# Kernel optimization log

Hardware: AMD Instinct MI355X
Metric: run time of the kernel (lower is better)

The kernel has to match this reference:

```python
"""Hybrid bidirectional encoder trunk: DEPTH layers of a gated parallel-branch token mixer plus a squared-ReLU MLP, then a final RMSNorm.

Inputs: x (BATCH, SEQ, D_MODEL) float32 plus per-layer parameters stacked on a leading DEPTH axis.
Output: (BATCH, SEQ, D_MODEL).

Each layer:
  xn = RMSNorm(x); h = xn @ w_in  (one combined input projection, columns partitioned among all branches and the merge gates)
  A: Conformer conv module (GLU -> centred depthwise conv width 31 -> LayerNorm -> swish)
  B: bidirectional chunked gated linear attention (GLA) with low-rank per-direction forget gates
  C: windowed (+-128) grouped-query attention with per-head sink logit and partial rotary, banded blocks
  D: multi-scale centred mean pooling (2/4/8/16) minus self, per-group linear map, per-channel scale
  each branch projected to D_MODEL, merged by per-channel sigmoid gates from xn, then one output projection
  x = x + merged;  x = x + MLP(RMSNorm(x)) with squared ReLU
"""
import jax, jax.numpy as jnp
from jax import lax
import numpy as np

D_MODEL = 1024
BATCH = 2
SEQ = 8192
DEPTH = 2

N_BRANCH = 4
BRANCH_WIDTH = D_MODEL // 4
EPS = 1e-6
CONV_CH = BRANCH_WIDTH
CONV_K = 31
GLA_HEADS = 4
GLA_DV = BRANCH_WIDTH // GLA_HEADS
GLA_DK = GLA_DV // 2
GLA_RANK = 16
GLA_TAU = 16.0
GLA_CHUNK = 64
ATT_HEADS = 4
ATT_KV_HEADS = 2
ATT_HD = BRANCH_WIDTH // ATT_HEADS
ATT_GROUP = ATT_HEADS // ATT_KV_HEADS
WINDOW = 128
ATT_BLOCK = 128
ROPE_THETA = 500000.0
ROPE_DIM = ATT_HD // 4
POOL_WIDTHS = (2, 4, 8, 16)
POOL_GROUP = BRANCH_WIDTH // len(POOL_WIDTHS)
D_FF = 4 * D_MODEL

IN_SPLITS = (
    2 * CONV_CH,
    GLA_HEADS * GLA_DK,
    GLA_HEADS * GLA_DK,
    GLA_HEADS * GLA_DV,
    GLA_HEADS * GLA_DV,
    2 * GLA_RANK,
    ATT_HEADS * ATT_HD,
    ATT_KV_HEADS * ATT_HD,
    ATT_KV_HEADS * ATT_HD,
    len(POOL_WIDTHS) * POOL_GROUP,
    N_BRANCH * D_MODEL,
)
D_IN = int(sum(IN_SPLITS))
IN_OFFSETS = [int(o) for o in np.cumsum(IN_SPLITS)[:-1]]


def rms_norm(x, g):
    xf = x.astype(jnp.float32)
    y = xf * lax.rsqrt(jnp.mean(xf * xf, axis=-1, keepdims=True) + EPS)
    return (y * g.astype(jnp.float32)).astype(x.dtype)


def conv_module(glu, conv_w, conv_b, ln_g, ln_b):
    a, gate = jnp.split(glu, 2, axis=-1)
    u = a * jax.nn.sigmoid(gate)
    y = lax.conv_general_dilated(
        u, conv_w[:, None, :], window_strides=(1,),
        padding=[(CONV_K // 2, CONV_K // 2)],
        dimension_numbers=("NWC", "WIO", "NWC"),
        feature_group_count=CONV_CH) + conv_b
    yf = y.astype(jnp.float32)
    mu = jnp.mean(yf, axis=-1, keepdims=True)
    var = jnp.mean(jnp.square(yf - mu), axis=-1, keepdims=True)
    yf = (yf - mu) * lax.rsqrt(var + EPS) * ln_g.astype(jnp.float32) + ln_b.astype(jnp.float32)
    return jax.nn.silu(yf).astype(glu.dtype)


def gla_one_direction(q, k, v, logg):
    b_, t, h, dk = q.shape
    dv = v.shape[-1]
    n = t // GLA_CHUNK

    def chunks(a):
        return jnp.swapaxes(a.reshape(b_, n, GLA_CHUNK, h, a.shape[-1]), 0, 1)

    bcum = jnp.cumsum(logg.reshape(b_, n, GLA_CHUNK, h, dk), axis=2)
    bcum = jnp.swapaxes(bcum, 0, 1)
    mask = jnp.tril(jnp.ones((GLA_CHUNK, GLA_CHUNK), dtype=bool))[None, :, :, None, None]

    def step(state, inp):
        qc, kc, vc, bc = inp
        decay = jnp.exp(jnp.where(mask, bc[:, :, None] - bc[:, None, :], -jnp.inf))
        scores = jnp.einsum('bihd,bjhd,bijhd->bhij', qc, kc, decay)
        o = (jnp.einsum('bhij,bjhe->bihe', scores, vc)
             + jnp.einsum('bihd,bhde->bihe', qc * jnp.exp(bc), state))
        blast = bc[:, -1]
        state = (jnp.exp(blast)[..., None] * state
                 + jnp.einsum('bjhd,bjhe->bhde', kc * jnp.exp(blast[:, None] - bc), vc))
        return state, o

    s0 = jnp.zeros((b_, h, dk, dv), jnp.float32)
    _, o = lax.scan(step, s0, (chunks(q), chunks(k), chunks(v), bcum))
    return jnp.swapaxes(o, 0, 1).reshape(b_, t, h, dv)


def gla_branch(gq, gk, gv, gr, glr, w_up, b_up, norm_g):
    b_, t, _ = gq.shape
    f32 = jnp.float32
    q = gq.astype(f32).reshape(b_, t, GLA_HEADS, GLA_DK) * (GLA_DK ** -0.5)
    k = gk.astype(f32).reshape(b_, t, GLA_HEADS, GLA_DK)
    v = gv.astype(f32).reshape(b_, t, GLA_HEADS, GLA_DV)
    z = jnp.einsum('btsr,srk->btsk', glr.reshape(b_, t, 2, GLA_RANK), w_up) + b_up
    logg = (jax.nn.log_sigmoid(z.astype(f32)) / GLA_TAU).reshape(b_, t, 2, GLA_HEADS, GLA_DK)
    o_f = gla_one_direction(q, k, v, logg[:, :, 0])
    o_b = jnp.flip(gla_one_direction(jnp.flip(q, 1), jnp.flip(k, 1), jnp.flip(v, 1),
                                     jnp.flip(logg[:, :, 1], 1)), 1)
    o = o_f + o_b
    o = o * lax.rsqrt(jnp.mean(o * o, axis=-1, keepdims=True) + EPS)
    o = o * norm_g.astype(f32).reshape(GLA_HEADS, GLA_DV)
    o = o * jax.nn.silu(gr.astype(f32).reshape(b_, t, GLA_HEADS, GLA_DV))
    return o.reshape(b_, t, GLA_HEADS * GLA_DV).astype(gq.dtype)


def partial_rope(x, pos):
    half = ROPE_DIM // 2
    inv = 1.0 / (ROPE_THETA ** (jnp.arange(0, ROPE_DIM, 2, dtype=jnp.float32) / ROPE_DIM))
    ang = pos.astype(jnp.float32)[:, None] * inv[None, :]
    cos = jnp.cos(ang)[None, :, None, :]
    sin = jnp.sin(ang)[None, :, None, :]
    xf = x.astype(jnp.float32)
    x1, x2, rest = xf[..., :half], xf[..., half:ROPE_DIM], xf[..., ROPE_DIM:]
    return jnp.concatenate([x1 * cos - x2 * sin, x2 * cos + x1 * sin, rest], axis=-1)


def window_attention(q, k, v, sink):
    b_, t = q.shape[0], q.shape[1]
    n = t // ATT_BLOCK
    qb = q.reshape(b_, n, ATT_BLOCK, ATT_KV_HEADS, ATT_GROUP, ATT_HD)

    def key_windows(a):
        ap = jnp.pad(a, ((0, 0), (ATT_BLOCK, ATT_BLOCK), (0, 0), (0, 0)))
        ap = ap.reshape(b_, n + 2, ATT_BLOCK, ATT_KV_HEADS, ATT_HD)
        return jnp.concatenate([ap[:, :-2], ap[:, 1:-1], ap[:, 2:]], axis=2)

    kw = key_windows(k)
    vw = key_windows(v)
    s = jnp.einsum('bnqkgd,bnskd->bnkgqs', qb, kw) * (ATT_HD ** -0.5)
    qpos = jnp.arange(n)[:, None] * ATT_BLOCK + jnp.arange(ATT_BLOCK)[None, :]
    kpos = jnp.arange(n)[:, None] * ATT_BLOCK - ATT_BLOCK + jnp.arange(3 * ATT_BLOCK)[None, :]
    valid = ((kpos[:, None, :] >= 0) & (kpos[:, None, :] < t)
             & (jnp.abs(qpos[:, :, None] - kpos[:, None, :]) <= WINDOW))
    s = jnp.where(valid[None, :, None, None], s, -jnp.inf)
    sk = sink.astype(jnp.float32).reshape(1, 1, ATT_KV_HEADS, ATT_GROUP, 1, 1)
    m = jnp.maximum(jnp.max(s, axis=-1, keepdims=True), sk)
    p = jnp.exp(s - m)
    denom = jnp.sum(p, axis=-1, keepdims=True) + jnp.exp(sk - m)
    o = jnp.einsum('bnkgqs,bnskd->bnqkgd', p / denom, vw)
    return o.reshape(b_, t, ATT_HEADS * ATT_HD)


def attention_branch(aq, ak, av, sink):
    b_, t, _ = aq.shape
    pos = jnp.arange(t)
    q = partial_rope(aq.reshape(b_, t, ATT_HEADS, ATT_HD), pos)
    k = partial_rope(ak.reshape(b_, t, ATT_KV_HEADS, ATT_HD), pos)
    v = av.astype(jnp.float32).reshape(b_, t, ATT_KV_HEADS, ATT_HD)
    return window_attention(q, k, v, sink).astype(aq.dtype)


def pool_branch(u, pool_w, pool_scale):
    b_, t, c = u.shape
    uf = u.astype(jnp.float32)
    cs = jnp.concatenate([jnp.zeros((b_, 1, c), jnp.float32), jnp.cumsum(uf, axis=1)], axis=1)
    pos = jnp.arange(t)
    outs = []
    for g, w in enumerate(POOL_WIDTHS):
        sl = slice(g * POOL_GROUP, (g + 1) * POOL_GROUP)
        lo = jnp.clip(pos - w // 2, 0, t)
        hi = jnp.clip(pos + w // 2, 0, t)
        csg = cs[:, :, sl]
        mean = (jnp.take(csg, hi, axis=1) - jnp.take(csg, lo, axis=1)) / (hi - lo).astype(jnp.float32)[None, :, None]
        outs.append(mean - uf[:, :, sl])
    d = jnp.stack(outs, axis=2)
    y = jnp.einsum('btgc,gcd->btgd', d, pool_w.astype(jnp.float32)).reshape(b_, t, c)
    return (y * pool_scale.astype(jnp.float32)).astype(u.dtype)


def mixer(xn, w_in, conv_w, conv_b, conv_ln_g, conv_ln_b, gla_w_up, gla_b_up, gla_norm_g,
          attn_sink, pool_w, pool_scale, w_branch, w_out):
    b_, t, _ = xn.shape
    h = xn @ w_in
    glu, gq, gk, gv, gr, glr, aq, ak, av, pin, gate = jnp.split(h, IN_OFFSETS, axis=-1)
    ya = conv_module(glu, conv_w, conv_b, conv_ln_g, conv_ln_b)
    yb = gla_branch(gq, gk, gv, gr, glr, gla_w_up, gla_b_up, gla_norm_g)
    yc = attention_branch(aq, ak, av, attn_sink)
    yd = pool_branch(pin, pool_w, pool_scale)
    ys = jnp.stack([ya, yb, yc, yd], axis=2)
    proj = jnp.einsum('btnc,ncd->btnd', ys, w_branch)
    g = jax.nn.sigmoid(gate.reshape(b_, t, N_BRANCH, D_MODEL))
    merged = jnp.sum(g * proj, axis=2)
    return merged @ w_out


def setup_inputs(seed: int = 0) -> dict:
    key = jax.random.key(seed)
    ks = jax.random.split(key, 19)
    nrm = jax.random.normal
    f32 = jnp.float32
    L = DEPTH
    return {
        "x": nrm(ks[0], (BATCH, SEQ, D_MODEL), f32),
        "norm_mix_g": 1.0 + 0.02 * nrm(ks[1], (L, D_MODEL), f32),
        "w_in": nrm(ks[2], (L, D_MODEL, D_IN), f32) * D_MODEL ** -0.5,
        "conv_w": nrm(ks[3], (L, CONV_K, CONV_CH), f32) * CONV_K ** -0.5,
        "conv_b": 0.02 * nrm(ks[4], (L, CONV_CH), f32),
        "conv_ln_g": 1.0 + 0.02 * nrm(ks[5], (L, CONV_CH), f32),
        "conv_ln_b": 0.02 * nrm(ks[6], (L, CONV_CH), f32),
        "gla_w_up": nrm(ks[7], (L, 2, GLA_RANK, GLA_HEADS * GLA_DK), f32) * GLA_RANK ** -0.5,
        "gla_b_up": 0.01 * nrm(ks[8], (L, 2, GLA_HEADS * GLA_DK), f32),
        "gla_norm_g": 1.0 + 0.02 * nrm(ks[9], (L, GLA_HEADS * GLA_DV), f32),
        "attn_sink": 0.5 * nrm(ks[10], (L, ATT_HEADS), f32),
        "pool_w": nrm(ks[11], (L, len(POOL_WIDTHS), POOL_GROUP, POOL_GROUP), f32) * POOL_GROUP ** -0.5,
        "pool_scale": 1.0 + 0.02 * nrm(ks[12], (L, BRANCH_WIDTH), f32),
        "w_branch": nrm(ks[13], (L, N_BRANCH, BRANCH_WIDTH, D_MODEL), f32) * BRANCH_WIDTH ** -0.5,
        "w_out": nrm(ks[14], (L, D_MODEL, D_MODEL), f32) * D_MODEL ** -0.5,
        "norm_ffn_g": 1.0 + 0.02 * nrm(ks[15], (L, D_MODEL), f32),
        "w_ffn_up": nrm(ks[16], (L, D_MODEL, D_FF), f32) * D_MODEL ** -0.5,
        "w_ffn_down": nrm(ks[17], (L, D_FF, D_MODEL), f32) * D_FF ** -0.5,
        "final_norm_g": 1.0 + 0.02 * nrm(ks[18], (D_MODEL,), f32),
    }


def reference(x, norm_mix_g, w_in, conv_w, conv_b, conv_ln_g, conv_ln_b, gla_w_up, gla_b_up,
              gla_norm_g, attn_sink, pool_w, pool_scale, w_branch, w_out, norm_ffn_g,
              w_ffn_up, w_ffn_down, final_norm_g):
    for l in range(DEPTH):
        xn = rms_norm(x, norm_mix_g[l])
        x = x + mixer(xn, w_in[l], conv_w[l], conv_b[l], conv_ln_g[l], conv_ln_b[l],
                      gla_w_up[l], gla_b_up[l], gla_norm_g[l], attn_sink[l],
                      pool_w[l], pool_scale[l], w_branch[l], w_out[l])
        hn = rms_norm(x, norm_ffn_g[l])
        x = x + jnp.square(jax.nn.relu(hn @ w_ffn_up[l])) @ w_ffn_down[l]
    return rms_norm(x, final_norm_g)
```

## Files before the change

kernel.hip:

```cpp
#ifndef CPU_EMU
#include <hip/hip_runtime.h>
#include <cstdio>
#include <cstdint>
#endif
#ifndef SEQ_T
#define SEQ_T 8192
#endif
#ifndef PH_MASK
#define PH_MASK 0xffff
#endif
#ifndef REP_ITEM
#define REP_ITEM -1
#endif
#ifndef REP_KIND
#define REP_KIND -1
#endif
#ifndef N_LAUNCH_MODE
#define N_LAUNCH_MODE 1
#endif

typedef unsigned short bf16_t;
typedef short bf16x8 __attribute__((ext_vector_type(8)));
typedef short s16x4 __attribute__((ext_vector_type(4)));
typedef float f32x4 __attribute__((ext_vector_type(4)));
typedef float f32x16 __attribute__((ext_vector_type(16)));
typedef unsigned u32x4 __attribute__((ext_vector_type(4)));
typedef unsigned u32x2 __attribute__((ext_vector_type(2)));
#ifdef CPU_EMU
#define DEVI static inline
#define DEVM inline
DEVI float ex2(float x) { return exp2f(x); }
DEVI float lg2(float x) { return log2f(x); }
DEVI float rcpf_(float x) { return 1.0f / x; }
DEVI float rsqf_(float x) { return 1.0f / sqrtf(x); }
DEVI f32x16 mfma32(bf16x8 a, bf16x8 b, f32x16 c) { return emu_mfma32(a, b, c); }
DEVI void wave_sync() { emu_wave->bar.wait(); }
DEVI int rfl(int x) { return x; }
#else
#define DEVI __device__ __forceinline__
#define DEVM __device__ __forceinline__
DEVI float ex2(float x) { return __builtin_amdgcn_exp2f(x); }
DEVI float lg2(float x) { return __builtin_amdgcn_logf(x); }
DEVI float rcpf_(float x) { return __builtin_amdgcn_rcpf(x); }
DEVI float rsqf_(float x) { return __builtin_amdgcn_rsqf(x); }
DEVI f32x16 mfma32(bf16x8 a, bf16x8 b, f32x16 c) { return __builtin_amdgcn_mfma_f32_32x32x16_bf16(a, b, c, 0, 0, 0); }
DEVI void wave_sync() { asm volatile("s_waitcnt lgkmcnt(0)" ::: "memory"); }
DEVI int rfl(int x) { return __builtin_amdgcn_readfirstlane(x); }
#endif
#ifdef CPU_EMU
DEVI int launder_tid() { return (int)threadIdx.x; }
#else
DEVI int launder_tid() { int t = threadIdx.x; asm volatile("" : "+v"(t)); return t; }
#endif
DEVI unsigned f2bf(float f) { unsigned u = __builtin_bit_cast(unsigned, f); return (u + 0x7fffu + ((u >> 16) & 1u)) >> 16; }
DEVI unsigned pk2(float lo, float hi) { return f2bf(lo) | (f2bf(hi) << 16); }
DEVI float bf2f(unsigned h) { return __builtin_bit_cast(float, h << 16); }
DEVI float bflo(unsigned w) { return __builtin_bit_cast(float, w << 16); }
DEVI float bfhi(unsigned w) { return __builtin_bit_cast(float, w & 0xffff0000u); }
constexpr float LOG2E = 1.4426950408889634f, LN2 = 0.6931471805599453f;
DEVI float sigmoidf_(float x) { return rcpf_(1.0f + ex2(-x * LOG2E)); }
DEVI float siluf_(float x) { return x * sigmoidf_(x); }
DEVI float logsigf_(float z) { const float a = fabsf(z); return fminf(z, 0.f) - LN2 * lg2(1.0f + ex2(-a * LOG2E)); }
DEVI float wave_sum(float v) {
#pragma unroll
    for (int o = 1; o < 64; o <<= 1) v += __shfl_xor(v, o);
    return v;
}

constexpr int BATCH = 2, SEQ = SEQ_T, M = BATCH * SEQ, D = 1024, DFF = 4096, NLAYER = 2;
constexpr int DIN_SRC = 6176;
constexpr int NHB = 2304, NGATE = 4096, NIN = NHB + NGATE;
constexpr int C_GLUA = 0, C_GLUG = 256, C_GQ = 512, C_GK = 640, C_GV = 768, C_GR = 1024, C_Z = 1280, C_AQ = 1536, C_AK = 1792, C_AV = 1920, C_PIN = 2048;
constexpr int SRC_GLR = 1280;
constexpr int NCH = SEQ / 64;
constexpr int NAB = SEQ / 128;
constexpr float EPS = 1e-6f;
constexpr int NTHREADS = 512, NWAVES = 8;
enum { I_X = 0, I_NMG, I_WIN, I_CW, I_CB, I_CLG, I_CLB, I_WUP, I_BUP, I_GNG, I_SINK, I_PW, I_PS, I_WBR, I_WOUT, I_NFG, I_WFU, I_WFD, I_FNG, N_INPUTS };
constexpr size_t al256(size_t x) { return (x + 255) & ~(size_t)255; }
constexpr size_t OFF_CTL = 0, CTL_BYTES = 1u << 20;
constexpr size_t SZ_WIN = (size_t)NIN * D * 2, SZ_WBR = (size_t)4 * D * 256 * 2, SZ_WOUT = (size_t)D * D * 2, SZ_WUP = (size_t)DFF * D * 2, SZ_WDN = (size_t)D * DFF * 2;
constexpr size_t OFF_WIN = OFF_CTL + CTL_BYTES, OFF_WBR = OFF_WIN + SZ_WIN, OFF_WOUT = OFF_WBR + SZ_WBR, OFF_WUP = OFF_WOUT + SZ_WOUT, OFF_WDN = OFF_WUP + SZ_WUP;
constexpr size_t OFF_ROPE = OFF_WDN + SZ_WDN, SZ_ROPE = al256((size_t)SEQ * 8 * 8);
constexpr size_t OFF_PWT = OFF_ROPE + SZ_ROPE, SZ_PWT = 4 * 64 * 64 * 2;
constexpr size_t OFF_XN = OFF_PWT + SZ_PWT, SZ_ACT = al256((size_t)M * D * 2);
constexpr size_t OFF_Y = OFF_XN + SZ_ACT;
constexpr size_t OFF_BIG = OFF_Y + SZ_ACT;
constexpr size_t OFF_HB = OFF_BIG, SZ_HB = al256((size_t)M * NHB * 2);
constexpr size_t OFF_GU = OFF_HB + SZ_HB, SZ_GU = al256((size_t)BATCH * 4 * 2 * NCH * 2048 * 4);
constexpr size_t OFF_GD = OFF_GU + SZ_GU, SZ_GD = al256((size_t)BATCH * 4 * 2 * NCH * 32 * 4);
constexpr size_t OFF_G = OFF_BIG, SZ_G = al256((size_t)M * NGATE * 2);
constexpr size_t OFF_UP = OFF_BIG;
constexpr size_t WS_END = OFF_BIG + (SZ_G > SZ_HB + SZ_GU + SZ_GD ? SZ_G : SZ_HB + SZ_GU + SZ_GD);
static_assert(WS_END <= 268435456, "workspace map exceeds 256 MiB");

struct Args { const float* in[N_INPUTS]; float* out; unsigned char* ws; int ph_lo, ph_hi; };

enum { PH_WCONV = 0, PH_NORM1, PH_GEMM_IN, PH_MIX1, PH_MIX2, PH_MIX3, PH_GEMM_G, PH_GEMM_M, PH_GEMM_O, PH_NORM2, PH_GEMM_U, PH_GEMM_D, PH_PER_LAYER };
constexpr int PH_FINAL = NLAYER * PH_PER_LAYER, N_PHASES = PH_FINAL + 1;

DEVI void transpose_item(const float* W, int ldw, int K, bf16_t* WT, int k0, int src_n0, int dst_n0, float* scr, int lane) {
#pragma unroll 8
    for (int i = 0; i < 32; ++i) { const int kk = 2 * i + (lane >> 5); scr[kk * 33 + (lane & 31)] = W[(size_t)(k0 + kk) * ldw + src_n0 + (lane & 31)]; }
    wave_sync();
    const int c = lane & 7;
#pragma unroll
    for (int j = 0; j < 4; ++j) { const int n = (lane >> 3) + 8 * j; const float* s = scr + (8 * c) * 33 + n;
        u32x4 o; o.x = pk2(s[0 * 33], s[1 * 33]); o.y = pk2(s[2 * 33], s[3 * 33]); o.z = pk2(s[4 * 33], s[5 * 33]); o.w = pk2(s[6 * 33], s[7 * 33]);
        *(u32x4*)(WT + (size_t)(dst_n0 + n) * K + k0 + 8 * c) = o; }
    wave_sync();
}
DEVI void zfold_item(const float* Win, const float* wup, bf16_t* WT, int k0, int zc0  , float* scr, int lane) {
    const int s = zc0 >> 7, kc = (zc0 & 127) + (lane & 31);
    float wu[16];
#pragma unroll
    for (int r = 0; r < 16; ++r) wu[r] = wup[(s * 16 + r) * 128 + kc];
    for (int i = 0; i < 32; ++i) { const int kk = 2 * i + (lane >> 5); const float* g = Win + (size_t)(k0 + kk) * DIN_SRC + SRC_GLR + s * 16; float a = 0.f;
#pragma unroll
        for (int r = 0; r < 16; ++r) a += g[r] * wu[r];
        scr[kk * 33 + (lane & 31)] = a; }
    wave_sync();
    const int c = lane & 7;
#pragma unroll
    for (int j = 0; j < 4; ++j) { const int n = (lane >> 3) + 8 * j; const float* sp = scr + (8 * c) * 33 + n;
        u32x4 o; o.x = pk2(sp[0 * 33], sp[1 * 33]); o.y = pk2(sp[2 * 33], sp[3 * 33]); o.z = pk2(sp[4 * 33], sp[5 * 33]); o.w = pk2(sp[6 * 33], sp[7 * 33]);
        *(u32x4*)(WT + (size_t)(C_Z + zc0 + n) * D + k0 + 8 * c) = o; }
    wave_sync();
}
DEVI void rope_entry(int pos, int i, float& c, float& s) {
    const double inv[8] = {1.0, 0.19392274474868576, 0.03760603093086393, 0.007292664737217109, 0.001414213562373095, 0.0002742481756762073, 5.318295896944988e-05, 1.031338537721246e-05};
    double iv = inv[0];
#pragma unroll
    for (int k = 1; k < 8; ++k) iv = (i == k) ? inv[k] : iv;
    double rev = (double)pos * iv * 0.15915494309189535; rev -= __builtin_rint(rev);
    double q4 = rev * 4.0; const double qn = __builtin_rint(q4); const double t = (q4 - qn) * 1.5707963267948966;
    const double t2 = t * t;
    double sp = t * (1.0 + t2 * (-1.0 / 6 + t2 * (1.0 / 120 + t2 * (-1.0 / 5040 + t2 * (1.0 / 362880 + t2 * (-1.0 / 39916800 + t2 * (1.0 / 6227020800.0)))))));
    double cp = 1.0 + t2 * (-0.5 + t2 * (1.0 / 24 + t2 * (-1.0 / 720 + t2 * (1.0 / 40320 + t2 * (-1.0 / 3628800 + t2 * (1.0 / 479001600.0))))));
    const int qi = ((int)qn) & 3;
    const double cs = (qi == 0) ? cp : (qi == 1) ? -sp : (qi == 2) ? -cp : sp;
    const double sn = (qi == 0) ? sp : (qi == 1) ? cp : (qi == 2) ? -sp : -cp;
    c = (float)cs; s = (float)sn;
}
DEVI void phase_wconv(const Args& a, unsigned char* lds, int layer) {
    const int tid = launder_tid(), lane = tid & 63, wave = rfl(tid >> 6);
    float* scr = (float*)(lds + wave * 8448);
    const int gw = blockIdx.x * NWAVES + wave, NGW = gridDim.x * NWAVES;
    const float* Win = a.in[I_WIN] + (size_t)layer * D * DIN_SRC; const float* wup = a.in[I_WUP] + (size_t)layer * 2 * 16 * 128;
    const float* Wbr = a.in[I_WBR] + (size_t)layer * 4 * 256 * D; const float* Wout = a.in[I_WOUT] + (size_t)layer * D * D;
    const float* Wfu = a.in[I_WFU] + (size_t)layer * D * DFF; const float* Wfd = a.in[I_WFD] + (size_t)layer * DFF * D;
    bf16_t* WIN_T = (bf16_t*)(a.ws + OFF_WIN); bf16_t* WBR_T = (bf16_t*)(a.ws + OFF_WBR); bf16_t* WOUT_T = (bf16_t*)(a.ws + OFF_WOUT);
    bf16_t* WUP_T = (bf16_t*)(a.ws + OFF_WUP); bf16_t* WDN_T = (bf16_t*)(a.ws + OFF_WDN);
    constexpr int I_IN = (D / 64) * (NIN / 32), I_BR = 4 * (256 / 64) * (D / 32), I_OUT = (D / 64) * (D / 32), I_UP = (D / 64) * (DFF / 32), I_DN = (DFF / 64) * (D / 32);
    constexpr int NITEMS = I_IN + I_BR + I_OUT + I_UP + I_DN;
    for (int it = gw; it < NITEMS; it += NGW) {
        int r = it;
        if (r < I_IN) { const int nblk = NIN / 32, kb = r / nblk, nb = r % nblk, n0 = nb * 32;
            if (n0 >= C_Z && n0 < C_AQ) zfold_item(Win, wup, WIN_T, kb * 64, n0 - C_Z, scr, lane);
            else transpose_item(Win, DIN_SRC, D, WIN_T, kb * 64, n0 < C_Z ? n0 : n0 - 224, n0, scr, lane);
            continue; } r -= I_IN;
        if (r < I_BR) { const int br = r / (I_BR / 4), q = r % (I_BR / 4), nblk = D / 32, kb = q / nblk, nb = q % nblk;
            transpose_item(Wbr + (size_t)br * 256 * D, D, 256, WBR_T + (size_t)br * D * 256, kb * 64, nb * 32, nb * 32, scr, lane); continue; } r -= I_BR;
        if (r < I_OUT) { const int nblk = D / 32, kb = r / nblk, nb = r % nblk; transpose_item(Wout, D, D, WOUT_T, kb * 64, nb * 32, nb * 32, scr, lane); continue; } r -= I_OUT;
        if (r < I_UP) { const int nblk = DFF / 32, kb = r / nblk, nb = r % nblk; transpose_item(Wfu, DFF, D, WUP_T, kb * 64, nb * 32, nb * 32, scr, lane); continue; } r -= I_UP;
        { const int nblk = D / 32, kb = r / nblk, nb = r % nblk; transpose_item(Wfd, D, DFF, WDN_T, kb * 64, nb * 32, nb * 32, scr, lane); }
    }
    { bf16_t* PWT = (bf16_t*)(a.ws + OFF_PWT); const float* pw = a.in[I_PW] + (size_t)layer * 4 * 64 * 64;
      for (int e = blockIdx.x * NTHREADS + tid; e < 4 * 64 * 64; e += gridDim.x * NTHREADS) { const int g = e >> 12, ee = (e >> 6) & 63, c = e & 63; PWT[e] = (bf16_t)f2bf(pw[(g * 64 + c) * 64 + ee]); } }
    if (layer == 0) { float* rope = (float*)(a.ws + OFF_ROPE);
        for (int e = blockIdx.x * NTHREADS + tid; e < SEQ * 8; e += gridDim.x * NTHREADS) { float c, s; rope_entry(e >> 3, e & 7, c, s); rope[2 * e] = c; rope[2 * e + 1] = s; } }
}

DEVI void phase_rmsnorm_bf16(const float* x, const float* g, bf16_t* out) {
    const int tid = launder_tid(), lane = tid & 63, wave = rfl(tid >> 6);
    const int gw = blockIdx.x * NWAVES + wave, NGW = gridDim.x * NWAVES;
    f32x4 gv[4];
#pragma unroll
    for (int j = 0; j < 4; ++j) gv[j] = *(const f32x4*)(g + 4 * lane + 256 * j);
    for (int m = gw; m < M; m += NGW) {
        const f32x4* xr = (const f32x4*)(x + (size_t)m * D) + lane; f32x4 v[4]; float s = 0.f;
#pragma unroll
        for (int j = 0; j < 4; ++j) { v[j] = xr[64 * j]; s += (v[j].x * v[j].x + v[j].y * v[j].y) + (v[j].z * v[j].z + v[j].w * v[j].w); }
        const float rstd = rsqf_(wave_sum(s) * (1.f / D) + EPS);
        u32x2* o8 = (u32x2*)(out + (size_t)m * D) + lane;
#pragma unroll
        for (int j = 0; j < 4; ++j) { u32x2 w; w.x = pk2(v[j].x * rstd * gv[j].x, v[j].y * rstd * gv[j].y); w.y = pk2(v[j].z * rstd * gv[j].z, v[j].w * rstd * gv[j].w); o8[64 * j] = w; }
    }
}
DEVI void phase_rmsnorm_f32_inplace(float* x, const float* g) {
    const int tid = launder_tid(), lane = tid & 63, wave = rfl(tid >> 6);
    const int gw = blockIdx.x * NWAVES + wave, NGW = gridDim.x * NWAVES;
    f32x4 gv[4];
#pragma unroll
    for (int j = 0; j < 4; ++j) gv[j] = *(const f32x4*)(g + 4 * lane + 256 * j);
    for (int m = gw; m < M; m += NGW) {
        f32x4* xr = (f32x4*)(x + (size_t)m * D) + lane; f32x4 v[4]; float s = 0.f;
#pragma unroll
        for (int j = 0; j < 4; ++j) { v[j] = xr[64 * j]; s += (v[j].x * v[j].x + v[j].y * v[j].y) + (v[j].z * v[j].z + v[j].w * v[j].w); }
        const float rstd = rsqf_(wave_sum(s) * (1.f / D) + EPS);
#pragma unroll
        for (int j = 0; j < 4; ++j) xr[64 * j] = v[j] * rstd * gv[j];
    }
}

DEVI void conv_item(const Args& a, unsigned char* lds, int layer, int item) {
    const int tid = launder_tid(), lane = tid & 63, wave = rfl(tid >> 6), c = tid & 255, hf = tid >> 8;
    const int b = item / (SEQ / 32), t0 = (item % (SEQ / 32)) * 32;
    const bf16_t* HB = (const bf16_t*)(a.ws + OFF_HB); bf16_t* Y = (bf16_t*)(a.ws + OFF_Y);
    float* u = (float*)lds; float* y = u + 62 * 256;
    for (int e = tid; e < 62 * 32; e += NTHREADS) { const int r = e >> 5, c8 = e & 31, t = t0 - 15 + r; f32x4 o0 = {}, o1 = {};
        if (t >= 0 && t < SEQ) { const bf16_t* hp = HB + (size_t)(b * SEQ + t) * NHB + c8 * 8; const u32x4 av = *(const u32x4*)(hp + C_GLUA), gv = *(const u32x4*)(hp + C_GLUG);
            o0 = (f32x4){bflo(av.x) * sigmoidf_(bflo(gv.x)), bfhi(av.x) * sigmoidf_(bfhi(gv.x)), bflo(av.y) * sigmoidf_(bflo(gv.y)), bfhi(av.y) * sigmoidf_(bfhi(gv.y))};
            o1 = (f32x4){bflo(av.z) * sigmoidf_(bflo(gv.z)), bfhi(av.z) * sigmoidf_(bfhi(gv.z)), bflo(av.w) * sigmoidf_(bflo(gv.w)), bfhi(av.w) * sigmoidf_(bfhi(gv.w))}; }
        *(f32x4*)(u + r * 256 + c8 * 8) = o0; *(f32x4*)(u + r * 256 + c8 * 8 + 4) = o1; }
    float w[31];
    const float* cw = a.in[I_CW] + (size_t)layer * 31 * 256;
#pragma unroll
    for (int k = 0; k < 31; ++k) w[k] = cw[k * 256 + c];
    const float bias = a.in[I_CB][layer * 256 + c];
    __syncthreads();
    { float acc[16];
#pragma unroll
      for (int i = 0; i < 16; ++i) acc[i] = bias;
      const float* up = u + hf * 16 * 256 + c;
#pragma unroll
      for (int r = 0; r < 46; ++r) { const float v = up[r * 256];
#pragma unroll
          for (int i = 0; i < 16; ++i) if (r - i >= 0 && r - i <= 30) acc[i] += v * w[r - i]; }
#pragma unroll
      for (int i = 0; i < 16; ++i) y[(hf * 16 + i) * 256 + c] = acc[i]; }
    __syncthreads();
    const f32x4 lg = *(const f32x4*)(a.in[I_CLG] + layer * 256 + 4 * lane), lb = *(const f32x4*)(a.in[I_CLB] + layer * 256 + 4 * lane);
#pragma unroll
    for (int i = 0; i < 4; ++i) { const int tt = wave * 4 + i; f32x4 v = *(const f32x4*)(y + tt * 256 + 4 * lane);
        const float mu = wave_sum((v.x + v.y) + (v.z + v.w)) * (1.f / 256); v = v - mu;
        const float var = wave_sum((v.x * v.x + v.y * v.y) + (v.z * v.z + v.w * v.w)) * (1.f / 256); const float rstd = rsqf_(var + EPS);
        v = v * rstd * lg + lb;
        u32x2 o; o.x = pk2(siluf_(v.x), siluf_(v.y)); o.y = pk2(siluf_(v.z), siluf_(v.w));
        *(u32x2*)(Y + (size_t)(b * SEQ + t0 + tt) * D + 0 + 4 * lane) = o; }
    __syncthreads();
}
constexpr int PD_LD = 264;
DEVI void pool_item(const Args& a, unsigned char* lds, int layer, int item) {
    const int tid = launder_tid(), lane = tid & 63, wave = rfl(tid >> 6), c = tid & 255, hf = tid >> 8;
    const int b = item / (SEQ / 32), t0 = (item % (SEQ / 32)) * 32;
    const bf16_t* HB = (const bf16_t*)(a.ws + OFF_HB); bf16_t* Y = (bf16_t*)(a.ws + OFF_Y);
    float* u = (float*)lds; bf16_t* ds = (bf16_t*)(u + 48 * 256);
    for (int e = tid; e < 48 * 32; e += NTHREADS) { const int r = e >> 5, c8 = e & 31, t = t0 - 8 + r; f32x4 o0 = {}, o1 = {};
        if (t >= 0 && t < SEQ) { const u32x4 v = *(const u32x4*)(HB + (size_t)(b * SEQ + t) * NHB + C_PIN + c8 * 8);
            o0 = (f32x4){bflo(v.x), bfhi(v.x), bflo(v.y), bfhi(v.y)}; o1 = (f32x4){bflo(v.z), bfhi(v.z), bflo(v.w), bfhi(v.w)}; }
        *(f32x4*)(u + r * 256 + c8 * 8) = o0; *(f32x4*)(u + r * 256 + c8 * 8 + 4) = o1; }
    __syncthreads();
    { const int gg = c >> 6, hw = 1 << gg;
      for (int i = 0; i < 16; ++i) { const int tt = hf * 16 + i, t = t0 + tt; const int lo = (t - hw) < 0 ? 0 : (t - hw), hi = (t + hw) > SEQ ? SEQ : (t + hw);
          float s = 0.f; for (int p = lo; p < hi; ++p) s += u[(p - t0 + 8) * 256 + c];
          ds[tt * PD_LD + c] = (bf16_t)f2bf(s / (float)(hi - lo) - u[(tt + 8) * 256 + c]); } }
    __syncthreads();
    { const int g = wave >> 1, et = wave & 1, r32 = lane & 31, hi = lane >> 5; const bf16_t* PWT = (const bf16_t*)(a.ws + OFF_PWT);
      f32x16 acc = {};
#pragma unroll
      for (int ks = 0; ks < 4; ++ks) { const bf16x8 af = *(const bf16x8*)(PWT + (size_t)(g * 64 + et * 32 + r32) * 64 + ks * 16 + hi * 8), bfr = *(const bf16x8*)(ds + r32 * PD_LD + g * 64 + ks * 16 + hi * 8); acc = mfma32(af, bfr, acc); }
      const float* psp = a.in[I_PS] + layer * 256 + g * 64 + et * 32 + 4 * hi; bf16_t* yp = Y + (size_t)(b * SEQ + t0 + r32) * D + 768 + g * 64 + et * 32 + 4 * hi;
#pragma unroll
      for (int g4 = 0; g4 < 4; ++g4) { const f32x4 ps = *(const f32x4*)(psp + 8 * g4); u32x2 w; w.x = pk2(acc[4 * g4] * ps[0], acc[4 * g4 + 1] * ps[1]); w.y = pk2(acc[4 * g4 + 2] * ps[2], acc[4 * g4 + 3] * ps[3]); *(u32x2*)(yp + 8 * g4) = w; } }
    __syncthreads();
}
DEVI int crow(int r, int hi) { return (r & 3) + 8 * (r >> 2) + 4 * hi; }
constexpr int KS_LD = 72, VT_LD = 388;
DEVI void attn_item(const Args& a, unsigned char* lds, int layer, int item) {
    const int tid = launder_tid(), lane = tid & 63, wave = rfl(tid >> 6);
    const int b = item / (2 * NAB), kv = (item / NAB) & 1, n = item % NAB;
    const bf16_t* HB = (const bf16_t*)(a.ws + OFF_HB); bf16_t* Y = (bf16_t*)(a.ws + OFF_Y); const float* rope = (const float*)(a.ws + OFF_ROPE);
    bf16_t* Ks = (bf16_t*)lds; bf16_t* Vt = Ks + 384 * KS_LD;
    const int kbase = n * 128 - 128;
    for (int e = tid; e < 384 * 8; e += NTHREADS) { const int wr = e >> 3, c8 = e & 7, kpos = kbase + wr;
        u32x4 kw = (u32x4){0u, 0u, 0u, 0u}, vw = (u32x4){0u, 0u, 0u, 0u};
        if (kpos >= 0 && kpos < SEQ) { const bf16_t* hp = HB + (size_t)(b * SEQ + kpos) * NHB;
            kw = *(const u32x4*)(hp + C_AK + kv * 64 + c8 * 8); vw = *(const u32x4*)(hp + C_AV + kv * 64 + c8 * 8);
            if (c8 < 2) { const u32x4 pw = *(const u32x4*)(hp + C_AK + kv * 64 + (c8 ^ 1) * 8); const float sg = c8 ? 1.f : -1.f; const float* rp = rope + (size_t)kpos * 16;
                float o[8];
#pragma unroll
                for (int j = 0; j < 4; ++j) { const float m0 = bflo(kw[j]), m1 = bfhi(kw[j]), p0 = bflo(pw[j]), p1 = bfhi(pw[j]);
                    o[2 * j] = m0 * rp[4 * j] + sg * p0 * rp[4 * j + 1]; o[2 * j + 1] = m1 * rp[4 * j + 2] + sg * p1 * rp[4 * j + 3]; }
                kw = (u32x4){pk2(o[0], o[1]), pk2(o[2], o[3]), pk2(o[4], o[5]), pk2(o[6], o[7])}; } }
        *(u32x4*)(Ks + wr * KS_LD + c8 * 8) = kw;
#pragma unroll
        for (int j = 0; j < 4; ++j) { Vt[(c8 * 8 + 2 * j) * VT_LD + wr] = (bf16_t)(vw[j] & 0xffffu); Vt[(c8 * 8 + 2 * j + 1) * VT_LD + wr] = (bf16_t)(vw[j] >> 16); } }
    const int g = wave >> 2, hq = kv * 2 + g, q0l = (wave & 3) * 32, ql = lane & 31, hi = lane >> 5, qpos = n * 128 + q0l + ql;
    bf16x8 qf[4];
    { const bf16_t* qp = HB + (size_t)(b * SEQ + qpos) * NHB + C_AQ + hq * 64 + hi * 8; const float* rp = rope + (size_t)qpos * 16; const float sg = hi ? 1.f : -1.f;
#pragma unroll
      for (int ds = 0; ds < 4; ++ds) { const u32x4 w = *(const u32x4*)(qp + ds * 16); float v[8];
#pragma unroll
          for (int j = 0; j < 4; ++j) { v[2 * j] = bflo(w[j]); v[2 * j + 1] = bfhi(w[j]); }
          if (ds == 0) {
#pragma unroll
              for (int j = 0; j < 8; ++j) { const float p = __shfl_xor(v[j], 32); v[j] = v[j] * rp[2 * j] + sg * p * rp[2 * j + 1]; } }
          u32x4 o = (u32x4){pk2(v[0] * 0.125f, v[1] * 0.125f), pk2(v[2] * 0.125f, v[3] * 0.125f), pk2(v[4] * 0.125f, v[5] * 0.125f), pk2(v[6] * 0.125f, v[7] * 0.125f)};
          qf[ds] = __builtin_bit_cast(bf16x8, o); } }
    __syncthreads();
    float m2 = a.in[I_SINK][layer * 4 + hq] * LOG2E, l_own = hi ? 0.f : 1.f;
    f32x16 o0 = {}, o1 = {};
    for (int kt = 0; kt < 9; ++kt) {
        const int wb = q0l + 32 * kt, kpos0 = kbase + wb;
        if (kpos0 < 0 || kpos0 >= SEQ) continue;
        f32x16 s = {};
#pragma unroll
        for (int ds = 0; ds < 4; ++ds) { const bf16x8 kf = *(const bf16x8*)(Ks + (wb + ql) * KS_LD + ds * 16 + hi * 8); s = mfma32(kf, qf[ds], s); }
        float mt = -INFINITY;
#pragma unroll
        for (int r = 0; r < 16; ++r) { const int kin = crow(r, hi); float v = s[r] * LOG2E;
            if (kt == 0 && kin < ql) v = -INFINITY;
            if (kt == 8 && kin > ql) v = -INFINITY;
            s[r] = v; mt = fmaxf(mt, v); }
        mt = fmaxf(mt, __shfl_xor(mt, 32));
        const float mn = fmaxf(m2, mt), alpha = ex2(m2 - mn); m2 = mn;
        float ps = 0.f;
#pragma unroll
        for (int r = 0; r < 16; ++r) { s[r] = ex2(s[r] - mn); ps += s[r]; }
        l_own = l_own * alpha + ps;
#pragma unroll
        for (int r = 0; r < 16; ++r) { o0[r] *= alpha; o1[r] *= alpha; }
        bf16x8 pb[2];
#pragma unroll
        for (int sI = 0; sI < 2; ++sI) { u32x4 w = (u32x4){pk2(s[8 * sI + 0], s[8 * sI + 1]), pk2(s[8 * sI + 2], s[8 * sI + 3]), pk2(s[8 * sI + 4], s[8 * sI + 5]), pk2(s[8 * sI + 6], s[8 * sI + 7])}; pb[sI] = __builtin_bit_cast(bf16x8, w); }
#pragma unroll
        for (int sI = 0; sI < 2; ++sI) {
            const bf16_t* v0 = Vt + (size_t)ql * VT_LD + wb + 16 * sI + 4 * hi;
            const s16x4 a0 = *(const s16x4*)(v0), a1 = *(const s16x4*)(v0 + 8), c0 = *(const s16x4*)(v0 + 32 * VT_LD), c1 = *(const s16x4*)(v0 + 32 * VT_LD + 8);
            o0 = mfma32((bf16x8){a0[0], a0[1], a0[2], a0[3], a1[0], a1[1], a1[2], a1[3]}, pb[sI], o0);
            o1 = mfma32((bf16x8){c0[0], c0[1], c0[2], c0[3], c1[0], c1[1], c1[2], c1[3]}, pb[sI], o1); }
    }
    const float linv = 1.0f / (l_own + __shfl_xor(l_own, 32));
    bf16_t* yp = Y + (size_t)(b * SEQ + qpos) * D + 512 + hq * 64 + 4 * hi;
#pragma unroll
    for (int g4 = 0; g4 < 4; ++g4) {
        u32x2 w0, w1; w0.x = pk2(o0[4 * g4] * linv, o0[4 * g4 + 1] * linv); w0.y = pk2(o0[4 * g4 + 2] * linv, o0[4 * g4 + 3] * linv);
        w1.x = pk2(o1[4 * g4] * linv, o1[4 * g4 + 1] * linv); w1.y = pk2(o1[4 * g4 + 2] * linv, o1[4 * g4 + 3] * linv);
        *(u32x2*)(yp + 8 * g4) = w0; *(u32x2*)(yp + 32 + 8 * g4) = w1; }
    __syncthreads();
}
DEVI void gla_prep(const Args& a, int layer, const bf16_t* hrow0, int h, int t, bool act, float* tot4  , float (&bcum)[16], float& total) {
    const int d = t & 31, dir = (t >> 5) & 1, seg = t >> 6;
    const float bu = a.in[I_BUP][(size_t)layer * 256 + dir * 128 + h * 32 + d];
    float lg[16];
    const bf16_t* zp = hrow0 + (size_t)(seg * 16) * NHB + C_Z + dir * 128 + h * 32 + d;
#pragma unroll
    for (int jj = 0; jj < 16; ++jj) lg[jj] = act ? logsigf_(bf2f(zp[(size_t)jj * NHB]) + bu) * (1.f / 16.f) : 0.f;
    float acc = 0.f;
    if (dir == 0) {
#pragma unroll
        for (int jj = 0; jj < 16; ++jj) { acc += lg[jj]; bcum[jj] = acc; } }
    else {
#pragma unroll
        for (int jj = 15; jj >= 0; --jj) { acc += lg[jj]; bcum[jj] = acc; } }
    tot4[seg * 64 + dir * 32 + d] = acc;
    __syncthreads();
    const float t0 = tot4[dir * 32 + d], t1 = tot4[64 + dir * 32 + d], t2 = tot4[128 + dir * 32 + d], t3 = tot4[192 + dir * 32 + d];
    total = (t0 + t1) + (t2 + t3);
    float off;
    if (dir == 0) off = (seg > 0 ? t0 : 0.f) + (seg > 1 ? t1 : 0.f) + (seg > 2 ? t2 : 0.f);
    else off = (seg < 3 ? t3 : 0.f) + (seg < 2 ? t2 : 0.f) + (seg < 1 ? t1 : 0.f);
#pragma unroll
    for (int jj = 0; jj < 16; ++jj) bcum[jj] += off;
}
constexpr int GVT_LD = 72, GQ_LD = 40;
DEVI void gla_stage_vt(const bf16_t* hrow0, int h, int t, bool act, bf16_t* Vt) {
    for (int e8 = t; e8 < 512; e8 += 256) { const int j = e8 >> 3, c8 = e8 & 7;
        u32x4 vw = (u32x4){0u, 0u, 0u, 0u}; if (act) vw = *(const u32x4*)(hrow0 + (size_t)j * NHB + C_GV + h * 64 + c8 * 8);
#pragma unroll
        for (int q = 0; q < 4; ++q) { Vt[(c8 * 8 + 2 * q) * GVT_LD + j] = (bf16_t)(vw[q] & 0xffffu); Vt[(c8 * 8 + 2 * q + 1) * GVT_LD + j] = (bf16_t)(vw[q] >> 16); } }
}
constexpr int GX_HALF = 9216 + 9216 + 1024;
DEVI void gla_x_pair(const Args& a, unsigned char* lds, int layer, int pair) {
    const int tid = launder_tid(), lane = tid & 63, wave = rfl(tid >> 6), hf = wave >> 2, t = tid & 255, w4 = wave & 3;
    constexpr int N_GX = BATCH * NCH * 4;
    const int item = pair * 2 + hf; const bool act = item < N_GX; const int it_ = act ? item : 0;
    const int h = it_ & 3, c = (it_ >> 2) % NCH, b = it_ / (4 * NCH);
    const bf16_t* hrow0 = (const bf16_t*)(a.ws + OFF_HB) + (size_t)(b * SEQ + c * 64) * NHB;
    unsigned char* base = lds + hf * GX_HALF;
    bf16_t* Kht = (bf16_t*)base; bf16_t* Vt = (bf16_t*)(base + 9216); float* tot4 = (float*)(base + 18432);
    float bc[16], total;
    gla_stage_vt(hrow0, h, t, act, Vt);
    gla_prep(a, layer, hrow0, h, t, act, tot4, bc, total);
    { const int d = t & 31, dir = (t >> 5) & 1, seg = t >> 6;
      const bf16_t* kp = hrow0 + (size_t)(seg * 16) * NHB + C_GK + h * 32 + d; unsigned w[8];
#pragma unroll
      for (int q = 0; q < 8; ++q) { const float k0 = act ? bf2f(kp[(size_t)(2 * q) * NHB]) : 0.f, k1 = act ? bf2f(kp[(size_t)(2 * q + 1) * NHB]) : 0.f;
          w[q] = pk2(k0 * ex2((total - bc[2 * q]) * LOG2E), k1 * ex2((total - bc[2 * q + 1]) * LOG2E)); }
      u32x4* dst = (u32x4*)(Kht + (dir * 32 + d) * GVT_LD + seg * 16); dst[0] = (u32x4){w[0], w[1], w[2], w[3]}; dst[1] = (u32x4){w[4], w[5], w[6], w[7]};
      if (seg == 0 && act) ((float*)(a.ws + OFF_GD))[((size_t)((b * 4 + h) * 2 + dir) * NCH + c) * 32 + d] = ex2(total * LOG2E); }
    __syncthreads();
    { const int et = w4 & 1, dir = w4 >> 1, r32 = lane & 31, hi = lane >> 5; f32x16 u = {};
#pragma unroll
      for (int ks = 0; ks < 4; ++ks) { const bf16x8 af = *(const bf16x8*)(Vt + (et * 32 + r32) * GVT_LD + ks * 16 + hi * 8), bfr = *(const bf16x8*)(Kht + (dir * 32 + r32) * GVT_LD + ks * 16 + hi * 8); u = mfma32(af, bfr, u); }
      if (act) { float* gu = (float*)(a.ws + OFF_GU) + ((size_t)((b * 4 + h) * 2 + dir) * NCH + c) * 2048;
#pragma unroll
          for (int r = 0; r < 16; ++r) gu[(et * 32 + crow(r, hi)) * 32 + r32] = u[r]; } }
    __syncthreads();
}
DEVI void gla_scan(const Args& a) {
    float* GU = (float*)(a.ws + OFF_GU); const float* GD = (const float*)(a.ws + OFF_GD);
    constexpr int TOTAL = BATCH * 4 * 2 * 2048, UNR = (NCH % 16 == 0) ? 16 : 4;
    const int tid = launder_tid(); if (tid >= 128) return;
    for (int eid = blockIdx.x * 128 + tid; eid < TOTAL; eid += gridDim.x * 128) {
        const int seq = eid >> 11, de = eid & 2047, d = de & 31, dir = seq & 1; float S = 0.f;
        for (int s0 = 0; s0 < NCH; s0 += UNR) { float u[UNR], dc[UNR];
#pragma unroll
            for (int k = 0; k < UNR; ++k) { const int c = dir ? NCH - 1 - (s0 + k) : s0 + k; u[k] = GU[((size_t)seq * NCH + c) * 2048 + de]; dc[k] = GD[((size_t)seq * NCH + c) * 32 + d]; }
#pragma unroll
            for (int k = 0; k < UNR; ++k) { const int c = dir ? NCH - 1 - (s0 + k) : s0 + k; GU[((size_t)seq * NCH + c) * 2048 + de] = S; S = dc[k] * S + u[k]; } }
    }
}
constexpr int GZ_HALF = 10240 + 10240 + 9216 + 10240 + 1024 + 512;
DEVI void gla_z_pair(const Args& a, unsigned char* lds, int layer, int pair) {
    const int tid = launder_tid(), lane = tid & 63, wave = rfl(tid >> 6), hf = wave >> 2, t = tid & 255, w4 = wave & 3;
    constexpr int N_GZ = BATCH * NCH * 4;
    const int item = pair * 2 + hf; const bool act = item < N_GZ; const int it_ = act ? item : 0;
    const int h = it_ & 3, c = (it_ >> 2) % NCH, b = it_ / (4 * NCH);
    const bf16_t* hrow0 = (const bf16_t*)(a.ws + OFF_HB) + (size_t)(b * SEQ + c * 64) * NHB;
    unsigned char* base = lds + hf * GZ_HALF;
    bf16_t* Qs = (bf16_t*)base; bf16_t* Ks = (bf16_t*)(base + 10240); bf16_t* Vt = (bf16_t*)(base + 20480); bf16_t* St = (bf16_t*)(base + 29696);
    float* tot4 = (float*)(base + 39936); float* rsum = (float*)(base + 40960);
    float bc[16], total;
    gla_stage_vt(hrow0, h, t, act, Vt);
    { const float* GU = (const float*)(a.ws + OFF_GU);
      for (int e4 = t; e4 < 1024; e4 += 256) { const int dir = e4 >> 9, ed = (e4 & 511) * 4, e = ed >> 5, d0 = ed & 31;
          f32x4 s = {}; if (act) s = *(const f32x4*)(GU + ((size_t)((b * 4 + h) * 2 + dir) * NCH + c) * 2048 + ed);
          u32x2 w; w.x = pk2(s[0], s[1]); w.y = pk2(s[2], s[3]); *(u32x2*)(St + (dir * 64 + e) * GQ_LD + d0) = w; } }
    gla_prep(a, layer, hrow0, h, t, act, tot4, bc, total);
    { const int d = t & 31, dir = (t >> 5) & 1, seg = t >> 6;
      const bf16_t* qp = hrow0 + (size_t)(seg * 16) * NHB + C_GQ + h * 32 + d; const bf16_t* kp = qp + (C_GK - C_GQ);
#pragma unroll
      for (int jj = 0; jj < 16; ++jj) { const float q = act ? bf2f(qp[(size_t)jj * NHB]) * 0.17677669529663687f : 0.f, k = act ? bf2f(kp[(size_t)jj * NHB]) : 0.f; const float bb = bc[jj] * LOG2E;
          Qs[(dir * 64 + seg * 16 + jj) * GQ_LD + d] = (bf16_t)f2bf(q * ex2(bb)); Ks[(dir * 64 + seg * 16 + jj) * GQ_LD + d] = (bf16_t)f2bf(k * ex2(-bb)); } }
    __syncthreads();
    const int itl = w4 & 1, et = w4 >> 1, r32 = lane & 31, hi = lane >> 5;
    bf16x8 qf[2][2];
#pragma unroll
    for (int dir = 0; dir < 2; ++dir)
#pragma unroll
        for (int ks = 0; ks < 2; ++ks) qf[dir][ks] = *(const bf16x8*)(Qs + (dir * 64 + itl * 32 + r32) * GQ_LD + ks * 16 + hi * 8);
    f32x16 o = {};
#pragma unroll
    for (int jt = 0; jt < 2; ++jt) {
        f32x16 xa = {};
        if (jt == itl) { f32x16 xf = {}, xb = {};
#pragma unroll
            for (int ks = 0; ks < 2; ++ks) { xf = mfma32(*(const bf16x8*)(Ks + (jt * 32 + r32) * GQ_LD + ks * 16 + hi * 8), qf[0][ks], xf);
                                             xb = mfma32(*(const bf16x8*)(Ks + (64 + jt * 32 + r32) * GQ_LD + ks * 16 + hi * 8), qf[1][ks], xb); }
#pragma unroll
            for (int r = 0; r < 16; ++r) { const int jl = crow(r, hi); xa[r] = (jl <= r32 ? xf[r] : 0.f) + (jl >= r32 ? xb[r] : 0.f); } }
        else { const int dir = jt < itl ? 0 : 1;
#pragma unroll
            for (int ks = 0; ks < 2; ++ks) xa = mfma32(*(const bf16x8*)(Ks + (dir * 64 + jt * 32 + r32) * GQ_LD + ks * 16 + hi * 8), qf[dir][ks], xa); }
#pragma unroll
        for (int s = 0; s < 2; ++s) { const u32x4 w = (u32x4){pk2(xa[8 * s + 0], xa[8 * s + 1]), pk2(xa[8 * s + 2], xa[8 * s + 3]), pk2(xa[8 * s + 4], xa[8 * s + 5]), pk2(xa[8 * s + 6], xa[8 * s + 7])};
            const bf16_t* vp = Vt + (et * 32 + r32) * GVT_LD + jt * 32 + 16 * s + 4 * hi; const s16x4 a0 = *(const s16x4*)vp, a1 = *(const s16x4*)(vp + 8);
            o = mfma32((bf16x8){a0[0], a0[1], a0[2], a0[3], a1[0], a1[1], a1[2], a1[3]}, __builtin_bit_cast(bf16x8, w), o); } }
#pragma unroll
    for (int dir = 0; dir < 2; ++dir)
#pragma unroll
        for (int ks = 0; ks < 2; ++ks) o = mfma32(*(const bf16x8*)(St + (dir * 64 + et * 32 + r32) * GQ_LD + ks * 16 + hi * 8), qf[dir][ks], o);
    float ss = 0.f;
#pragma unroll
    for (int r = 0; r < 16; ++r) ss += o[r] * o[r];
    ss += __shfl_xor(ss, 32);
    if (hi == 0) rsum[et * 64 + itl * 32 + r32] = ss;
    __syncthreads();
    if (act) { const int il = itl * 32 + r32; const float rstd = rsqf_((rsum[il] + rsum[64 + il]) * (1.f / 64.f) + EPS);
        const bf16_t* grp = hrow0 + (size_t)il * NHB + C_GR + h * 64 + et * 32 + 4 * hi; const float* ngp = a.in[I_GNG] + layer * 256 + h * 64 + et * 32 + 4 * hi;
        bf16_t* yp = (bf16_t*)(a.ws + OFF_Y) + (size_t)(b * SEQ + c * 64 + il) * D + 256 + h * 64 + et * 32 + 4 * hi;
#pragma unroll
        for (int g4 = 0; g4 < 4; ++g4) { const u32x2 gw = *(const u32x2*)(grp + 8 * g4); const f32x4 ng = *(const f32x4*)(ngp + 8 * g4);
            u32x2 w; w.x = pk2(o[4 * g4] * rstd * ng[0] * siluf_(bflo(gw.x)), o[4 * g4 + 1] * rstd * ng[1] * siluf_(bfhi(gw.x)));
            w.y = pk2(o[4 * g4 + 2] * rstd * ng[2] * siluf_(bflo(gw.y)), o[4 * g4 + 3] * rstd * ng[3] * siluf_(bfhi(gw.y)));
            *(u32x2*)(yp + 8 * g4) = w; } }
    __syncthreads();
}
DEVI void phase_mix1(const Args& a, unsigned char* lds, int layer) {
    constexpr int N_ATT = BATCH * 2 * NAB, N_CONV = BATCH * (SEQ / 32), N_POOL = N_CONV, N_GXP = BATCH * NCH * 4 / 2, N_ALL = N_ATT + N_CONV + N_POOL + N_GXP;
    for (int it = blockIdx.x; it < N_ALL; it += gridDim.x) { int r = it;
        if (r < N_ATT) { for (int q_ = 0; q_ < (REP_ITEM == 0 ? 2 : 1); ++q_) attn_item(a, lds, layer, r); continue; } r -= N_ATT;
        if (r < N_CONV) { for (int q_ = 0; q_ < (REP_ITEM == 1 ? 2 : 1); ++q_) conv_item(a, lds, layer, r); continue; } r -= N_CONV;
        if (r < N_POOL) { for (int q_ = 0; q_ < (REP_ITEM == 2 ? 2 : 1); ++q_) pool_item(a, lds, layer, r); continue; } r -= N_POOL;
        for (int q_ = 0; q_ < (REP_ITEM == 3 ? 2 : 1); ++q_) gla_x_pair(a, lds, layer, r); }
}
DEVI void phase_mix3(const Args& a, unsigned char* lds, int layer) {
    constexpr int N_GZP = BATCH * NCH * 4 / 2;
    for (int it = blockIdx.x; it < N_GZP; it += gridDim.x) for (int q_ = 0; q_ < (REP_ITEM == 4 ? 2 : 1); ++q_) gla_z_pair(a, lds, layer, it);
}

namespace pg8 {
constexpr int BM = 256, BK = 64, HALF = 128, HTB = HALF * BK * 2, STAGE_BYTES = 8 * HTB, NXCD = 8, WGM = 8;
DEVI int lds_byte(int r, int c) { const int st = (r >> 4) * 2 + (c >> 5), rr = r & 15, cc = c & 31, ob = rr * 64 + cc * 2; return st * 1024 + (ob ^ (((ob >> 9) & 1) << 5)); }
DEVI void stage_rc(int b, int& R, int& C) { const int st = b / 1024, sb = b % 1024, swz = sb ^ (((sb >> 9) & 1) << 5); R = (st >> 1) * 16 + swz / 64; C = (st & 1) * 32 + (swz % 64) / 2; }
DEVI int perm32(int rho) { const int n = rho >> 4, i = rho & 15; return 8 * (i >> 2) + 4 * n + (i & 3); }
struct Unit { int pm, pn, br; };
struct Gemm { const bf16_t* A; const bf16_t* Bt; int K, lda, ldb; size_t a_br, b_br; };
struct StaticOrder {
    int nM, nN, nwg, G, c;
    DEVM void init(int Mr, int N, int G_, int c_) { nM = Mr / BM; nN = N / BM; nwg = nM * nN; G = G_; c = c_; }
    DEVM bool tile(long L, Unit& u) const {
        if (L >= nwg) return false;
        int wgid = (int)L; { const int q = nwg / NXCD, r = nwg % NXCD, xcd = wgid % NXCD, off = wgid / NXCD; wgid = (xcd < r ? xcd * (q + 1) : r * (q + 1) + (xcd - r) * q) + off; }
        const int nig = WGM * nN, gid = wgid / nig, fm = gid * WGM, gsz = (nM - fm) < WGM ? (nM - fm) : WGM;
        u.pm = fm + ((wgid % nig) % gsz); u.pn = (wgid % nig) / gsz; u.br = 0; return true;
    }
    DEVM bool next(int i, Unit& u) const { return tile((long)i * G + c, u); }
};
struct BranchOrder : StaticOrder {
    DEVM bool next(int i, Unit& u) const { if (!tile((long)(i >> 2) * G + c, u)) return false; u.br = i & 3; return true; }
};
template <int ACT  > struct EpiBf16 {
    static constexpr bool PERM = true;
    bf16_t* O; int ldc;
    DEVM void operator()(const f32x4 (&acc)[2][2][4][2], const Unit& u, int wr, int wc, int fr, int fq) const {
        const int row0 = u.pm * BM + wr * 64 + fr, col0 = u.pn * BM + wc * 32 + 8 * fq;
#pragma unroll
        for (int ai = 0; ai < 2; ++ai)
#pragma unroll
            for (int m = 0; m < 4; ++m) { bf16_t* rowp = O + (size_t)(row0 + ai * HALF + m * 16) * ldc + col0;
#pragma unroll
                for (int bj = 0; bj < 2; ++bj) { f32x4 v0 = acc[ai][bj][m][0], v1 = acc[ai][bj][m][1];
                    if (ACT == 1) {
#pragma unroll
                        for (int q = 0; q < 4; ++q) { v0[q] = sigmoidf_(v0[q]); v1[q] = sigmoidf_(v1[q]); } }
                    if (ACT == 2) {
#pragma unroll
                        for (int q = 0; q < 4; ++q) { const float r0 = fmaxf(v0[q], 0.f), r1 = fmaxf(v1[q], 0.f); v0[q] = r0 * r0; v1[q] = r1 * r1; } }
                    u32x4 w; w.x = pk2(v0[0], v0[1]); w.y = pk2(v0[2], v0[3]); w.z = pk2(v1[0], v1[1]); w.w = pk2(v1[2], v1[3]);
                    *(u32x4*)(rowp + bj * HALF) = w; } }
    }
};
struct EpiMerge {
    static constexpr bool PERM = true;
    bf16_t* O; const bf16_t* G;
    DEVM void operator()(const f32x4 (&acc)[2][2][4][2], const Unit& u, int wr, int wc, int fr, int fq) const {
        const int row0 = u.pm * BM + wr * 64 + fr, col0 = u.pn * BM + wc * 32 + 8 * fq;
#pragma unroll
        for (int ai = 0; ai < 2; ++ai)
#pragma unroll
            for (int m = 0; m < 4; ++m) { const size_t row = (size_t)(row0 + ai * HALF + m * 16); bf16_t* rowp = O + row * D + col0; const bf16_t* gp = G + row * NGATE + u.br * D + col0;
#pragma unroll
                for (int bj = 0; bj < 2; ++bj) { const f32x4 v0 = acc[ai][bj][m][0], v1 = acc[ai][bj][m][1];
                    const u32x4 gw = *(const u32x4*)(gp + bj * HALF);
                    float o[8] = {v0[0] * bflo(gw.x), v0[1] * bfhi(gw.x), v0[2] * bflo(gw.y), v0[3] * bfhi(gw.y), v1[0] * bflo(gw.z), v1[1] * bfhi(gw.z), v1[2] * bflo(gw.w), v1[3] * bfhi(gw.w)};
                    if (u.br != 0) { const u32x4 pw = *(const u32x4*)(rowp + bj * HALF);
                        o[0] += bflo(pw.x); o[1] += bfhi(pw.x); o[2] += bflo(pw.y); o[3] += bfhi(pw.y); o[4] += bflo(pw.z); o[5] += bfhi(pw.z); o[6] += bflo(pw.w); o[7] += bfhi(pw.w); }
                    u32x4 w; w.x = pk2(o[0], o[1]); w.y = pk2(o[2], o[3]); w.z = pk2(o[4], o[5]); w.w = pk2(o[6], o[7]);
                    *(u32x4*)(rowp + bj * HALF) = w; }
#ifndef CPU_EMU
                asm volatile("" ::: "memory");
#endif
            }
    }
};
struct EpiResF32 {
    static constexpr bool PERM = false;
    const float* base; float* out;
    DEVM void operator()(const f32x4 (&acc)[2][2][4][2], const Unit& u, int wr, int wc, int fr, int fq) const {
        const int row0 = u.pm * BM + wr * 64 + fr, col0 = u.pn * BM + wc * 32 + 4 * fq;
#pragma unroll
        for (int ai = 0; ai < 2; ++ai)
#pragma unroll
            for (int m = 0; m < 4; ++m) { const size_t off = (size_t)(row0 + ai * HALF + m * 16) * D + col0;
#pragma unroll
                for (int bj = 0; bj < 2; ++bj)
#pragma unroll
                    for (int n = 0; n < 2; ++n) { const f32x4 bs = *(const f32x4*)(base + off + bj * HALF + n * 16); *(f32x4*)(out + off + bj * HALF + n * 16) = bs + acc[ai][bj][m][n]; } }
    }
};
#ifndef CPU_EMU
#define PG8_LAS __attribute__((address_space(3)))
template <class Epi, class Sched, bool ALIGN_EPI = true>
__device__ __forceinline__ void gemm_phase(PG8_LAS unsigned char* lds, const Gemm g, const Sched& S, const Epi& E) {
    int tid_ = threadIdx.x; asm volatile("" : "+v"(tid_));
    const int tid = tid_, wid = __builtin_amdgcn_readfirstlane(tid >> 6), lane = tid & 63, wr = wid >> 2, wc = wid & 3, fr = lane & 15, fq = lane >> 4;
    const int K = g.K, nt = K / BK;
    unsigned voffA[2], voffB[2];
#pragma unroll
    for (int i = 0; i < 2; ++i) { int R, C; stage_rc(tid * 16 + i * 8192, R, C); const int Rb = Epi::PERM ? ((R & ~31) + perm32(R & 31)) : R;
        voffA[i] = (unsigned)(R * g.lda + C) * 2u; voffB[i] = (unsigned)(Rb * g.ldb + C) * 2u; }
    const size_t kstep = (size_t)(BK * 2);
    const size_t hstepA = (size_t)HALF * g.lda * 2, hstepB = (size_t)HALF * g.ldb * 2;
    const size_t tstepA = 2 * hstepA, tstepB = 2 * hstepB;
    const unsigned ldsw = (unsigned)wid * 1024u;
    const int aoff = lds_byte(wr * 64 + fr, fq * 8), boff = lds_byte(wc * 32 + fr, fq * 8);
#define PG8_SA(b, h) (((b) * 2 + (h)) * HTB)
#define PG8_SB(b, h) ((4 + (b) * 2 + (h)) * HTB)
#define PG8_STAGE(bufoff, gbase, voff) do { _Pragma("unroll") for (int _i = 0; _i < 2; ++_i) \
        __builtin_amdgcn_global_load_lds((const unsigned*)((const char*)(gbase) + (voff)[_i]), (PG8_LAS unsigned*)(lds + (bufoff) + ldsw + _i * 8192), 16, 0, 0); } while (0)
#define PG8_LDA(dst, b, h) do { _Pragma("unroll") for (int m = 0; m < 4; ++m) _Pragma("unroll") for (int k = 0; k < 2; ++k) dst[m][k] = *(const PG8_LAS bf16x8*)(lds + PG8_SA(b, h) + aoff + m * 2048 + k * 1024); } while (0)
#define PG8_LDB(dst, b, h) do { _Pragma("unroll") for (int n = 0; n < 2; ++n) _Pragma("unroll") for (int k = 0; k < 2; ++k) dst[n][k] = *(const PG8_LAS bf16x8*)(lds + PG8_SB(b, h) + boff + n * 2048 + k * 1024); } while (0)
#define PG8_MMA(ai, bj, At, Bt) do { __builtin_amdgcn_s_setprio(1); _Pragma("unroll") for (int m = 0; m < 4; ++m) _Pragma("unroll") for (int n = 0; n < 2; ++n) _Pragma("unroll") for (int k = 0; k < 2; ++k) \
        acc[ai][bj][m][n] = __builtin_amdgcn_mfma_f32_16x16x32_bf16(Bt[n][k], At[m][k], acc[ai][bj][m][n], 0, 0, 0); __builtin_amdgcn_s_setprio(0); } while (0)
#define PG8_WAIT_V(n) asm volatile("s_waitcnt vmcnt(" #n ")" ::: "memory")
#define PG8_WAIT_L(n) asm volatile("s_waitcnt lgkmcnt(" #n ")" ::: "memory")
#define PG8_BAR __builtin_amdgcn_s_barrier()
#define PG8_SCHED __builtin_amdgcn_sched_barrier(0)
#define PG8_ABASE(u) ((const char*)(g.A + (size_t)(u).br * g.a_br) + (size_t)(u).pm * tstepA)
#define PG8_BBASE(u) ((const char*)(g.Bt + (size_t)(u).br * g.b_br) + (size_t)(u).pn * tstepB)
    Unit cur, nxt; int ui = 0;
    if (!S.next(0, cur)) return;
    f32x4 acc[2][2][4][2];
#pragma unroll
    for (int a = 0; a < 2; ++a)
#pragma unroll
        for (int b = 0; b < 2; ++b)
#pragma unroll
            for (int m = 0; m < 4; ++m)
#pragma unroll
                for (int n = 0; n < 2; ++n) acc[a][b][m][n] = (f32x4){0.f, 0.f, 0.f, 0.f};
    bf16x8 At[4][2], B0[2][2], B1[2][2];
    const char* cA = PG8_ABASE(cur); const char* cB = PG8_BBASE(cur);
    PG8_STAGE(PG8_SB(0, 0), cB, voffB); PG8_STAGE(PG8_SB(0, 1), cB + hstepB, voffB); PG8_STAGE(PG8_SA(0, 0), cA, voffA); PG8_STAGE(PG8_SA(0, 1), cA + hstepA, voffA);
    if (wr == 1) PG8_BAR;
    PG8_WAIT_V(2); PG8_BAR;
    PG8_STAGE(PG8_SB(1, 0), cB + kstep, voffB); PG8_STAGE(PG8_SA(1, 0), cA + kstep, voffA); PG8_STAGE(PG8_SB(1, 1), cB + hstepB + kstep, voffB);
    PG8_WAIT_V(6); PG8_BAR;
    for (;;) {
        const bool has_next = S.next(ui + 1, nxt);
        const char* nA = has_next ? PG8_ABASE(nxt) : cA; const char* nB = has_next ? PG8_BBASE(nxt) : cB;
#pragma nounroll
        for (int t = 0; t < nt; t += 2) {
            const bool last = (t == nt - 2);
            const char* a1 = cA + (size_t)(t + 1) * kstep;
            const char* a2 = last ? nA : cA + (size_t)(t + 2) * kstep; const char* b2 = last ? nB : cB + (size_t)(t + 2) * kstep;
            const char* a3 = a2 + kstep; const char* b3 = b2 + kstep;
            PG8_LDB(B0, 0, 0); PG8_LDB(B1, 0, 1); PG8_SCHED; PG8_LDA(At, 0, 0); PG8_STAGE(PG8_SA(1, 1), a1 + hstepA, voffA);
            PG8_WAIT_V(8); PG8_WAIT_L(0); PG8_BAR; PG8_MMA(0, 0, At, B0); PG8_MMA(0, 1, At, B1); PG8_BAR; PG8_SCHED;
            PG8_LDA(At, 0, 1); PG8_STAGE(PG8_SB(0, 0), b2, voffB); PG8_STAGE(PG8_SB(0, 1), b2 + hstepB, voffB); PG8_STAGE(PG8_SA(0, 0), a2, voffA);
            PG8_WAIT_V(8); PG8_WAIT_L(0); PG8_BAR; PG8_MMA(1, 0, At, B0); PG8_MMA(1, 1, At, B1); PG8_BAR; PG8_SCHED;
            PG8_LDB(B0, 1, 0); PG8_LDB(B1, 1, 1); PG8_SCHED; PG8_LDA(At, 1, 0); PG8_STAGE(PG8_SA(0, 1), a2 + hstepA, voffA);
            PG8_WAIT_V(8); PG8_WAIT_L(0); PG8_BAR; PG8_MMA(0, 0, At, B0); PG8_MMA(0, 1, At, B1); PG8_BAR; PG8_SCHED;
            PG8_LDA(At, 1, 1); PG8_STAGE(PG8_SB(1, 0), b3, voffB); PG8_STAGE(PG8_SB(1, 1), b3 + hstepB, voffB); PG8_STAGE(PG8_SA(1, 0), a3, voffA);
            PG8_WAIT_V(8); PG8_WAIT_L(0); PG8_BAR; PG8_MMA(1, 0, At, B0); PG8_MMA(1, 1, At, B1); PG8_BAR; PG8_SCHED;
        }
        if constexpr (ALIGN_EPI) { if (wr == 0) PG8_BAR; }
        E(acc, cur, wr, wc, fr, fq);
        if (!has_next) break;
#pragma unroll
        for (int a = 0; a < 2; ++a)
#pragma unroll
            for (int b = 0; b < 2; ++b)
#pragma unroll
                for (int m = 0; m < 4; ++m)
#pragma unroll
                    for (int n = 0; n < 2; ++n) acc[a][b][m][n] = (f32x4){0.f, 0.f, 0.f, 0.f};
        cur = nxt; cA = nA; cB = nB; ++ui;
        if constexpr (ALIGN_EPI) { if (wr == 1) PG8_BAR; }
    }
    PG8_WAIT_V(0);
    if constexpr (!ALIGN_EPI) { if (wr == 0) PG8_BAR; }
    PG8_BAR;
#undef PG8_SA
#undef PG8_SB
#undef PG8_STAGE
#undef PG8_LDA
#undef PG8_LDB
#undef PG8_MMA
#undef PG8_WAIT_V
#undef PG8_WAIT_L
#undef PG8_BAR
#undef PG8_SCHED
#undef PG8_ABASE
#undef PG8_BBASE
}
#endif
}

#ifndef CPU_EMU
#define LAS __attribute__((address_space(3)))
#define XB_TMO      128
#define XB_XCNT(j)  (256  + 64 * (j))
#define XB_XSUB(j)  (1280 + 64 * (j))
#define XB_XGEN(j)  (2304 + 64 * (j))
#define XB_TOP      3328
#define XB_TOPGEN   3392
#define XCD_BAR_WORDS 3456
#define XB_SPIN_CAP (1u << 20)
__device__ __forceinline__ unsigned xb_ld(unsigned* p)              { return __hip_atomic_load(p, __ATOMIC_RELAXED, __HIP_MEMORY_SCOPE_AGENT); }
__device__ __forceinline__ unsigned xb_add(unsigned* p, unsigned v) { return __hip_atomic_fetch_add(p, v, __ATOMIC_RELAXED, __HIP_MEMORY_SCOPE_AGENT); }
__device__ __forceinline__ unsigned xb_xcc_id() { return (unsigned)__builtin_amdgcn_s_getreg((3 << 11) | 20) & 0xFu; }
#define XB_SPIN(cond, bar) do { unsigned _sp = 0; while (cond) { __builtin_amdgcn_s_sleep(1); \
    if ((++_sp & 255u) == 0u) { if (xb_ld(&(bar)[XB_TMO])) break; if (_sp > XB_SPIN_CAP) { atomicAdd(&(bar)[XB_TMO], 1u); break; } } } } while (0)
struct XcdBarrier { unsigned* bar; unsigned x; volatile LAS unsigned* st; };
__device__ __forceinline__ XcdBarrier xcd_barrier_post(unsigned* bar, volatile LAS unsigned* st) {
    XcdBarrier b; b.bar = bar; b.x = xb_xcc_id(); b.st = st;
    if (threadIdx.x == 0) (void)xb_add(&bar[XB_XCNT(b.x)], 1u);
    return b;
}
__device__ __forceinline__ void xcd_barrier_complete(unsigned* bar, unsigned x, unsigned& nloc, unsigned& nx) {
    const unsigned G = gridDim.x * gridDim.y * gridDim.z;
    unsigned sum, cnt, mine, sp = 0u;
    for (;;) {
        sum = 0u; cnt = 0u; mine = 0u;
#pragma unroll
        for (unsigned j = 0; j < 16; ++j) { const unsigned c = xb_ld(&bar[XB_XCNT(j)]); sum += c; cnt += (c > 0u) ? 1u : 0u; mine = (j == x) ? c : mine; }
        if (sum == G) break;
        __builtin_amdgcn_s_sleep(1);
        if ((++sp & 255u) == 0u) { if (xb_ld(&bar[XB_TMO])) break; if (sp > XB_SPIN_CAP) { atomicAdd(&bar[XB_TMO], 1u); break; } }
    }
    nloc = mine > 0u ? mine : 1u; nx = cnt > 0u ? cnt : 1u;
}
__device__ __forceinline__ void xcd_barrier(const XcdBarrier& b) {
    asm volatile("s_waitcnt vmcnt(0)" ::: "memory");
    __syncthreads();
    if (threadIdx.x == 0) {
        unsigned* bar = b.bar;
        __builtin_amdgcn_s_waitcnt(0);
        unsigned nloc = b.st[0], nx = b.st[1];
        if (nloc == 0u) { xcd_barrier_complete(bar, b.x, nloc, nx); b.st[0] = nloc; b.st[1] = nx; }
        const unsigned old = xb_add(&bar[XB_XSUB(b.x)], 1u);
        const unsigned gen = old / nloc;
        if (old + 1u == (gen + 1u) * nloc) {
            __builtin_amdgcn_fence(__ATOMIC_RELEASE, "agent");
            asm volatile("s_waitcnt vmcnt(0)" ::: "memory");
            const unsigned og = xb_add(&bar[XB_TOP], 1u);
            const unsigned tg = og / nx;
            if (og + 1u == (tg + 1u) * nx) xb_add(&bar[XB_TOPGEN], 1u);
            else XB_SPIN(xb_ld(&bar[XB_TOPGEN]) == tg, bar);
            __builtin_amdgcn_fence(__ATOMIC_ACQUIRE, "agent");
            xb_add(&bar[XB_XGEN(b.x)], 1u);
            asm volatile("s_waitcnt vmcnt(0)" ::: "memory");
        } else {
            XB_SPIN(xb_ld(&bar[XB_XGEN(b.x)]) == gen, bar);
            __builtin_amdgcn_fence(__ATOMIC_ACQUIRE, "agent");
            asm volatile("s_waitcnt vmcnt(0)" ::: "memory");
        }
    }
    __syncthreads();
}
constexpr int LDS_BYTES = 147456;
constexpr int LDSCTL_OFF = 131072 + 320;
__global__ void __launch_bounds__(NTHREADS, 2) mega_fwd(Args a) {
    extern __shared__ __attribute__((aligned(16))) unsigned char lds[];
    __attribute__((address_space(3))) unsigned char* lds3 = (__attribute__((address_space(3))) unsigned char*)lds;
    unsigned char* ws = a.ws;
    bf16_t* XN = (bf16_t*)(ws + OFF_XN); bf16_t* Yb = (bf16_t*)(ws + OFF_Y); bf16_t* HB = (bf16_t*)(ws + OFF_HB); bf16_t* Gb = (bf16_t*)(ws + OFF_G); bf16_t* UP = (bf16_t*)(ws + OFF_UP);
    const bf16_t* WIN_T = (const bf16_t*)(ws + OFF_WIN); const bf16_t* WBR_T = (const bf16_t*)(ws + OFF_WBR); const bf16_t* WOUT_T = (const bf16_t*)(ws + OFF_WOUT);
    const bf16_t* WUP_T = (const bf16_t*)(ws + OFF_WUP); const bf16_t* WDN_T = (const bf16_t*)(ws + OFF_WDN);
    const int G = gridDim.x, bid = blockIdx.x;
    const int lo = a.ph_lo, hi = a.ph_hi;
    volatile LAS unsigned* MISC = (volatile LAS unsigned*)(lds3 + LDSCTL_OFF);
    if (threadIdx.x < 16) MISC[threadIdx.x] = 0u;
    __syncthreads();
    XcdBarrier bar; bar.bar = (unsigned*)(ws + OFF_CTL) + 4096; bar.x = 0; bar.st = nullptr;
    if (hi - lo > 1) bar = xcd_barrier_post((unsigned*)(ws + OFF_CTL) + 4096, MISC + 8);
#define SEAM(p) do { if (lo <= (p) && (p) + 1 < hi) xcd_barrier(bar); } while (0)
#define IN_PH(p) ((((PH_MASK) >> ((p) % PH_PER_LAYER + ((p) == PH_FINAL ? PH_PER_LAYER : 0))) & 1) && lo <= (p) && (p) < hi)
#pragma unroll
    for (int layer = 0; layer < NLAYER; ++layer) {
        const int pb = layer * PH_PER_LAYER;
        const float* xin = layer == 0 ? a.in[I_X] : a.out;
        for (int rep_ = 0; rep_ < (REP_KIND == PH_WCONV ? 2 : 1); ++rep_) if (IN_PH(pb + PH_WCONV)) phase_wconv(a, lds, layer);
        SEAM(pb + PH_WCONV);
        for (int rep_ = 0; rep_ < (REP_KIND == PH_NORM1 ? 2 : 1); ++rep_) if (IN_PH(pb + PH_NORM1)) phase_rmsnorm_bf16(xin, a.in[I_NMG] + layer * D, XN);
        SEAM(pb + PH_NORM1);
        for (int rep_ = 0; rep_ < (REP_KIND == PH_GEMM_IN ? 2 : 1); ++rep_) if (IN_PH(pb + PH_GEMM_IN)) { pg8::Gemm g{XN, WIN_T, D, D, D, 0, 0}; pg8::StaticOrder S; S.init(M, NHB, G, bid); pg8::EpiBf16<0> E{HB, NHB};
            pg8::gemm_phase<pg8::EpiBf16<0>, pg8::StaticOrder>(lds3, g, S, E); }
        SEAM(pb + PH_GEMM_IN);
        for (int rep_ = 0; rep_ < (REP_KIND == PH_MIX1 ? 2 : 1); ++rep_) if (IN_PH(pb + PH_MIX1)) phase_mix1(a, lds, layer);
        SEAM(pb + PH_MIX1);
        for (int rep_ = 0; rep_ < (REP_KIND == PH_MIX2 ? 2 : 1); ++rep_) if (IN_PH(pb + PH_MIX2)) gla_scan(a);
        SEAM(pb + PH_MIX2);
        for (int rep_ = 0; rep_ < (REP_KIND == PH_MIX3 ? 2 : 1); ++rep_) if (IN_PH(pb + PH_MIX3)) phase_mix3(a, lds, layer);
        SEAM(pb + PH_MIX3);
        for (int rep_ = 0; rep_ < (REP_KIND == PH_GEMM_G ? 2 : 1); ++rep_) if (IN_PH(pb + PH_GEMM_G)) { pg8::Gemm g{XN, WIN_T + (size_t)NHB * D, D, D, D, 0, 0}; pg8::StaticOrder S; S.init(M, NGATE, G, bid); pg8::EpiBf16<1> E{Gb, NGATE};
            pg8::gemm_phase<pg8::EpiBf16<1>, pg8::StaticOrder>(lds3, g, S, E); }
        SEAM(pb + PH_GEMM_G);
        for (int rep_ = 0; rep_ < (REP_KIND == PH_GEMM_M ? 2 : 1); ++rep_) if (IN_PH(pb + PH_GEMM_M)) { pg8::Gemm g{Yb, WBR_T, 256, D, 256, 256, (size_t)D * 256}; pg8::BranchOrder S; S.init(M, D, G, bid); pg8::EpiMerge E{XN, Gb};
            pg8::gemm_phase<pg8::EpiMerge, pg8::BranchOrder>(lds3, g, S, E); }
        SEAM(pb + PH_GEMM_M);
        for (int rep_ = 0; rep_ < (REP_KIND == PH_GEMM_O ? 2 : 1); ++rep_) if (IN_PH(pb + PH_GEMM_O)) { pg8::Gemm g{XN, WOUT_T, D, D, D, 0, 0}; pg8::StaticOrder S; S.init(M, D, G, bid); pg8::EpiResF32 E{xin, a.out};
            pg8::gemm_phase<pg8::EpiResF32, pg8::StaticOrder>(lds3, g, S, E); }
        SEAM(pb + PH_GEMM_O);
        for (int rep_ = 0; rep_ < (REP_KIND == PH_NORM2 ? 2 : 1); ++rep_) if (IN_PH(pb + PH_NORM2)) phase_rmsnorm_bf16(a.out, a.in[I_NFG] + layer * D, XN);
        SEAM(pb + PH_NORM2);
        for (int rep_ = 0; rep_ < (REP_KIND == PH_GEMM_U ? 2 : 1); ++rep_) if (IN_PH(pb + PH_GEMM_U)) { pg8::Gemm g{XN, WUP_T, D, D, D, 0, 0}; pg8::StaticOrder S; S.init(M, DFF, G, bid); pg8::EpiBf16<2> E{UP, DFF};
            pg8::gemm_phase<pg8::EpiBf16<2>, pg8::StaticOrder>(lds3, g, S, E); }
        SEAM(pb + PH_GEMM_U);
        for (int rep_ = 0; rep_ < (REP_KIND == PH_GEMM_D ? 2 : 1); ++rep_) if (IN_PH(pb + PH_GEMM_D)) { pg8::Gemm g{UP, WDN_T, DFF, DFF, DFF, 0, 0}; pg8::StaticOrder S; S.init(M, D, G, bid); pg8::EpiResF32 E{a.out, a.out};
            pg8::gemm_phase<pg8::EpiResF32, pg8::StaticOrder>(lds3, g, S, E); }
        SEAM(pb + PH_GEMM_D);
    }
    if (IN_PH(PH_FINAL)) phase_rmsnorm_f32_inplace(a.out, a.in[I_FNG]);
#undef IN_PH
#undef SEAM
}

extern "C" void kernel_launch(void* const* d_in, const int* in_sizes, int n_in, void* d_out, int out_size, void* d_ws, size_t ws_size, hipStream_t stream) {
    static int grid = 0;
    if (grid == 0) {
        if (n_in != N_INPUTS || out_size != M * D || ws_size < WS_END) { fprintf(stderr, "kernel_launch: unexpected shapes (n_in %d out %d ws %zu)\n", n_in, out_size, ws_size); grid = -1; return; }
        int dev = 0, cus = 0;
        if (hipGetDevice(&dev) != hipSuccess || hipDeviceGetAttribute(&cus, hipDeviceAttributeMultiprocessorCount, dev) != hipSuccess) { grid = -1; return; }
        if (hipFuncSetAttribute((const void*)mega_fwd, hipFuncAttributeMaxDynamicSharedMemorySize, LDS_BYTES) != hipSuccess) { fprintf(stderr, "kernel_launch: hipFuncSetAttribute failed\n"); grid = -1; return; }
        grid = cus;
    }
    if (grid < 0) return;
    Args a{};
    for (int i = 0; i < N_INPUTS; ++i) a.in[i] = (const float*)d_in[i];
    a.out = (float*)d_out; a.ws = (unsigned char*)d_ws;
#if N_LAUNCH_MODE == 0
    for (int ph = 0; ph < N_PHASES; ++ph) { a.ph_lo = ph; a.ph_hi = ph + 1; hipLaunchKernelGGL(mega_fwd, dim3(grid), dim3(NTHREADS), LDS_BYTES, stream, a); }
#else
    if (hipMemsetAsync((char*)d_ws + OFF_CTL, 0, 65536, stream) != hipSuccess) { fprintf(stderr, "kernel_launch: memset failed\n"); return; }
    a.ph_lo = 0; a.ph_hi = N_PHASES;
    hipLaunchKernelGGL(mega_fwd, dim3(grid), dim3(NTHREADS), LDS_BYTES, stream, a);
#endif
}
#endif
```

Measured before the change: 1.702 ms.

## Fuse RMSNorm into GEMM epilogues and fold norm gains into weights

Removes the two standalone RMSNorm phases per layer. The norm gains are folded into the transposed bf16 weights at conversion time. Residual GEMM epilogues now write the f32 residual, a bf16 copy and per-row partial sums of squares, and the following GEMMs rescale rows by rsqrt from a per-block LDS table built before each GEMM. It also reads kernel arguments through the kernarg segment pointer to cut register pressure. This saves two full-activation passes and two grid barriers per layer. In exchange, the GEMM input is the unnormalized bf16 residual with scaling applied after accumulation, which shifts rounding behaviour.

```diff
diff --git a/kernel.hip b/kernel.hip
--- a/kernel.hip
+++ b/kernel.hip
@@ -57,6 +57,7 @@
 DEVI float bf2f(unsigned h) { return __builtin_bit_cast(float, h << 16); }
 DEVI float bflo(unsigned w) { return __builtin_bit_cast(float, w << 16); }
 DEVI float bfhi(unsigned w) { return __builtin_bit_cast(float, w & 0xffff0000u); }
+struct pg8_unit_fwd { int pm, pn, br, ui; };
 constexpr float LOG2E = 1.4426950408889634f, LN2 = 0.6931471805599453f;
 DEVI float sigmoidf_(float x) { return rcpf_(1.0f + ex2(-x * LOG2E)); }
 DEVI float siluf_(float x) { return x * sigmoidf_(x); }
@@ -83,7 +84,8 @@
 constexpr size_t OFF_WIN = OFF_CTL + CTL_BYTES, OFF_WBR = OFF_WIN + SZ_WIN, OFF_WOUT = OFF_WBR + SZ_WBR, OFF_WUP = OFF_WOUT + SZ_WOUT, OFF_WDN = OFF_WUP + SZ_WUP;
 constexpr size_t OFF_ROPE = OFF_WDN + SZ_WDN, SZ_ROPE = al256((size_t)SEQ * 8 * 8);
 constexpr size_t OFF_PWT = OFF_ROPE + SZ_ROPE, SZ_PWT = 4 * 64 * 64 * 2;
-constexpr size_t OFF_XN = OFF_PWT + SZ_PWT, SZ_ACT = al256((size_t)M * D * 2);
+constexpr size_t OFF_PART = OFF_PWT + SZ_PWT, SZ_PART = al256((size_t)M * 16 * 4);
+constexpr size_t OFF_XN = OFF_PART + SZ_PART, SZ_ACT = al256((size_t)M * D * 2);
 constexpr size_t OFF_Y = OFF_XN + SZ_ACT;
 constexpr size_t OFF_BIG = OFF_Y + SZ_ACT;
 constexpr size_t OFF_HB = OFF_BIG, SZ_HB = al256((size_t)M * NHB * 2);
@@ -95,22 +97,29 @@
 static_assert(WS_END <= 268435456, "workspace map exceeds 256 MiB");
 
 struct Args { const float* in[N_INPUTS]; float* out; unsigned char* ws; int ph_lo, ph_hi; };
-
-enum { PH_WCONV = 0, PH_NORM1, PH_GEMM_IN, PH_MIX1, PH_MIX2, PH_MIX3, PH_GEMM_G, PH_GEMM_M, PH_GEMM_O, PH_NORM2, PH_GEMM_U, PH_GEMM_D, PH_PER_LAYER };
+#ifdef CPU_EMU
+typedef const Args* KArgs;
+#else
+typedef const Args __attribute__((address_space(4)))* KArgs;
+DEVI KArgs kargs() { KArgs p = (KArgs)__builtin_amdgcn_kernarg_segment_ptr(); asm volatile("" : "+s"(p)); return p; }
+#endif
+
+enum { PH_WCONV = 0, PH_GEMM_IN, PH_MIX1, PH_MIX2, PH_MIX3, PH_GEMM_G, PH_GEMM_M, PH_GEMM_O, PH_GEMM_U, PH_GEMM_D, PH_PER_LAYER };
 constexpr int PH_FINAL = NLAYER * PH_PER_LAYER, N_PHASES = PH_FINAL + 1;
 
-DEVI void transpose_item(const float* W, int ldw, int K, bf16_t* WT, int k0, int src_n0, int dst_n0, float* scr, int lane) {
+DEVI void transpose_item(const float* W, int ldw, int K, bf16_t* WT, int k0, int src_n0, int dst_n0, float* scr, int lane, const float* ksc = nullptr  ) {
 #pragma unroll 8
     for (int i = 0; i < 32; ++i) { const int kk = 2 * i + (lane >> 5); scr[kk * 33 + (lane & 31)] = W[(size_t)(k0 + kk) * ldw + src_n0 + (lane & 31)]; }
+    const int c = lane & 7;
+    f32x4 g0 = (f32x4){1.f, 1.f, 1.f, 1.f}, g1 = g0; if (ksc) { g0 = *(const f32x4*)(ksc + k0 + 8 * c); g1 = *(const f32x4*)(ksc + k0 + 8 * c + 4); }
     wave_sync();
-    const int c = lane & 7;
 #pragma unroll
     for (int j = 0; j < 4; ++j) { const int n = (lane >> 3) + 8 * j; const float* s = scr + (8 * c) * 33 + n;
-        u32x4 o; o.x = pk2(s[0 * 33], s[1 * 33]); o.y = pk2(s[2 * 33], s[3 * 33]); o.z = pk2(s[4 * 33], s[5 * 33]); o.w = pk2(s[6 * 33], s[7 * 33]);
+        u32x4 o; o.x = pk2(s[0 * 33] * g0[0], s[1 * 33] * g0[1]); o.y = pk2(s[2 * 33] * g0[2], s[3 * 33] * g0[3]); o.z = pk2(s[4 * 33] * g1[0], s[5 * 33] * g1[1]); o.w = pk2(s[6 * 33] * g1[2], s[7 * 33] * g1[3]);
         *(u32x4*)(WT + (size_t)(dst_n0 + n) * K + k0 + 8 * c) = o; }
     wave_sync();
 }
-DEVI void zfold_item(const float* Win, const float* wup, bf16_t* WT, int k0, int zc0  , float* scr, int lane) {
+DEVI void zfold_item(const float* Win, const float* wup, bf16_t* WT, int k0, int zc0  , float* scr, int lane, const float* ksc) {
     const int s = zc0 >> 7, kc = (zc0 & 127) + (lane & 31);
     float wu[16];
 #pragma unroll
@@ -119,11 +128,12 @@
 #pragma unroll
         for (int r = 0; r < 16; ++r) a += g[r] * wu[r];
         scr[kk * 33 + (lane & 31)] = a; }
+    const int c = lane & 7;
+    const f32x4 g0 = *(const f32x4*)(ksc + k0 + 8 * c), g1 = *(const f32x4*)(ksc + k0 + 8 * c + 4);
     wave_sync();
-    const int c = lane & 7;
 #pragma unroll
     for (int j = 0; j < 4; ++j) { const int n = (lane >> 3) + 8 * j; const float* sp = scr + (8 * c) * 33 + n;
-        u32x4 o; o.x = pk2(sp[0 * 33], sp[1 * 33]); o.y = pk2(sp[2 * 33], sp[3 * 33]); o.z = pk2(sp[4 * 33], sp[5 * 33]); o.w = pk2(sp[6 * 33], sp[7 * 33]);
+        u32x4 o; o.x = pk2(sp[0 * 33] * g0[0], sp[1 * 33] * g0[1]); o.y = pk2(sp[2 * 33] * g0[2], sp[3 * 33] * g0[3]); o.z = pk2(sp[4 * 33] * g1[0], sp[5 * 33] * g1[1]); o.w = pk2(sp[6 * 33] * g1[2], sp[7 * 33] * g1[3]);
         *(u32x4*)(WT + (size_t)(C_Z + zc0 + n) * D + k0 + 8 * c) = o; }
     wave_sync();
 }
@@ -142,35 +152,58 @@
     const double sn = (qi == 0) ? sp : (qi == 1) ? cp : (qi == 2) ? -sp : -cp;
     c = (float)cs; s = (float)sn;
 }
-DEVI void phase_wconv(const Args& a, unsigned char* lds, int layer) {
+DEVI void phase_wconv(KArgs a, unsigned char* lds, int layer) {
     const int tid = launder_tid(), lane = tid & 63, wave = rfl(tid >> 6);
     float* scr = (float*)(lds + wave * 8448);
     const int gw = blockIdx.x * NWAVES + wave, NGW = gridDim.x * NWAVES;
-    const float* Win = a.in[I_WIN] + (size_t)layer * D * DIN_SRC; const float* wup = a.in[I_WUP] + (size_t)layer * 2 * 16 * 128;
-    const float* Wbr = a.in[I_WBR] + (size_t)layer * 4 * 256 * D; const float* Wout = a.in[I_WOUT] + (size_t)layer * D * D;
-    const float* Wfu = a.in[I_WFU] + (size_t)layer * D * DFF; const float* Wfd = a.in[I_WFD] + (size_t)layer * DFF * D;
-    bf16_t* WIN_T = (bf16_t*)(a.ws + OFF_WIN); bf16_t* WBR_T = (bf16_t*)(a.ws + OFF_WBR); bf16_t* WOUT_T = (bf16_t*)(a.ws + OFF_WOUT);
-    bf16_t* WUP_T = (bf16_t*)(a.ws + OFF_WUP); bf16_t* WDN_T = (bf16_t*)(a.ws + OFF_WDN);
+    const float* Win = a->in[I_WIN] + (size_t)layer * D * DIN_SRC; const float* wup = a->in[I_WUP] + (size_t)layer * 2 * 16 * 128;
+    const float* Wbr = a->in[I_WBR] + (size_t)layer * 4 * 256 * D; const float* Wout = a->in[I_WOUT] + (size_t)layer * D * D;
+    const float* Wfu = a->in[I_WFU] + (size_t)layer * D * DFF; const float* Wfd = a->in[I_WFD] + (size_t)layer * DFF * D;
+    const float* gmix = a->in[I_NMG] + layer * D; const float* gffn = a->in[I_NFG] + layer * D;
+    bf16_t* WIN_T = (bf16_t*)(a->ws + OFF_WIN); bf16_t* WBR_T = (bf16_t*)(a->ws + OFF_WBR); bf16_t* WOUT_T = (bf16_t*)(a->ws + OFF_WOUT);
+    bf16_t* WUP_T = (bf16_t*)(a->ws + OFF_WUP); bf16_t* WDN_T = (bf16_t*)(a->ws + OFF_WDN);
     constexpr int I_IN = (D / 64) * (NIN / 32), I_BR = 4 * (256 / 64) * (D / 32), I_OUT = (D / 64) * (D / 32), I_UP = (D / 64) * (DFF / 32), I_DN = (DFF / 64) * (D / 32);
     constexpr int NITEMS = I_IN + I_BR + I_OUT + I_UP + I_DN;
     for (int it = gw; it < NITEMS; it += NGW) {
         int r = it;
         if (r < I_IN) { const int nblk = NIN / 32, kb = r / nblk, nb = r % nblk, n0 = nb * 32;
-            if (n0 >= C_Z && n0 < C_AQ) zfold_item(Win, wup, WIN_T, kb * 64, n0 - C_Z, scr, lane);
-            else transpose_item(Win, DIN_SRC, D, WIN_T, kb * 64, n0 < C_Z ? n0 : n0 - 224, n0, scr, lane);
+            if (n0 >= C_Z && n0 < C_AQ) zfold_item(Win, wup, WIN_T, kb * 64, n0 - C_Z, scr, lane, gmix);
+            else transpose_item(Win, DIN_SRC, D, WIN_T, kb * 64, n0 < C_Z ? n0 : n0 - 224, n0, scr, lane, gmix);
             continue; } r -= I_IN;
         if (r < I_BR) { const int br = r / (I_BR / 4), q = r % (I_BR / 4), nblk = D / 32, kb = q / nblk, nb = q % nblk;
             transpose_item(Wbr + (size_t)br * 256 * D, D, 256, WBR_T + (size_t)br * D * 256, kb * 64, nb * 32, nb * 32, scr, lane); continue; } r -= I_BR;
         if (r < I_OUT) { const int nblk = D / 32, kb = r / nblk, nb = r % nblk; transpose_item(Wout, D, D, WOUT_T, kb * 64, nb * 32, nb * 32, scr, lane); continue; } r -= I_OUT;
-        if (r < I_UP) { const int nblk = DFF / 32, kb = r / nblk, nb = r % nblk; transpose_item(Wfu, DFF, D, WUP_T, kb * 64, nb * 32, nb * 32, scr, lane); continue; } r -= I_UP;
+        if (r < I_UP) { const int nblk = DFF / 32, kb = r / nblk, nb = r % nblk; transpose_item(Wfu, DFF, D, WUP_T, kb * 64, nb * 32, nb * 32, scr, lane, gffn); continue; } r -= I_UP;
         { const int nblk = D / 32, kb = r / nblk, nb = r % nblk; transpose_item(Wfd, D, DFF, WDN_T, kb * 64, nb * 32, nb * 32, scr, lane); }
     }
-    { bf16_t* PWT = (bf16_t*)(a.ws + OFF_PWT); const float* pw = a.in[I_PW] + (size_t)layer * 4 * 64 * 64;
+    { bf16_t* PWT = (bf16_t*)(a->ws + OFF_PWT); const float* pw = a->in[I_PW] + (size_t)layer * 4 * 64 * 64;
       for (int e = blockIdx.x * NTHREADS + tid; e < 4 * 64 * 64; e += gridDim.x * NTHREADS) { const int g = e >> 12, ee = (e >> 6) & 63, c = e & 63; PWT[e] = (bf16_t)f2bf(pw[(g * 64 + c) * 64 + ee]); } }
-    if (layer == 0) { float* rope = (float*)(a.ws + OFF_ROPE);
+    if (layer == 0) { float* rope = (float*)(a->ws + OFF_ROPE);
         for (int e = blockIdx.x * NTHREADS + tid; e < SEQ * 8; e += gridDim.x * NTHREADS) { float c, s; rope_entry(e >> 3, e & 7, c, s); rope[2 * e] = c; rope[2 * e + 1] = s; } }
 }
 
+DEVI void phase_x_to_bf16(const float* x, bf16_t* xb, float* part) {
+    const int tid = launder_tid(), lane = tid & 63, wave = rfl(tid >> 6);
+    const int gw = blockIdx.x * NWAVES + wave, NGW = gridDim.x * NWAVES;
+    for (int m = gw; m < M; m += NGW) {
+        const f32x4* xr = (const f32x4*)(x + (size_t)m * D) + lane; f32x4 v[4]; float s = 0.f;
+#pragma unroll
+        for (int j = 0; j < 4; ++j) { v[j] = xr[64 * j]; s += (v[j].x * v[j].x + v[j].y * v[j].y) + (v[j].z * v[j].z + v[j].w * v[j].w); }
+        s = wave_sum(s);
+        u32x2* o8 = (u32x2*)(xb + (size_t)m * D) + lane;
+#pragma unroll
+        for (int j = 0; j < 4; ++j) { u32x2 w; w.x = pk2(v[j].x, v[j].y); w.y = pk2(v[j].z, v[j].w); o8[64 * j] = w; }
+        if (lane < 16) part[(size_t)m * 16 + lane] = lane == 0 ? s : 0.f;
+    }
+}
+template <class Sched> DEVI void prep_rstd(const Sched& S, const float* part, float* tab) {
+    const int tid = launder_tid();
+    pg8_unit_fwd u;
+    for (int ui = 0; S.next(ui, u); ++ui)
+        for (int r = tid; r < 256; r += NTHREADS) { const f32x4* p = (const f32x4*)(part + (size_t)(u.pm * 256 + r) * 16); const f32x4 s = (p[0] + p[1]) + (p[2] + p[3]);
+            tab[ui * 256 + r] = rsqf_(((s.x + s.y) + (s.z + s.w)) * (1.f / D) + EPS); }
+    __syncthreads();
+}
 DEVI void phase_rmsnorm_bf16(const float* x, const float* g, bf16_t* out) {
     const int tid = launder_tid(), lane = tid & 63, wave = rfl(tid >> 6);
     const int gw = blockIdx.x * NWAVES + wave, NGW = gridDim.x * NWAVES;
@@ -203,10 +236,10 @@
     }
 }
 
-DEVI void conv_item(const Args& a, unsigned char* lds, int layer, int item) {
+DEVI void conv_item(KArgs a, unsigned char* lds, int layer, int item) {
     const int tid = launder_tid(), lane = tid & 63, wave = rfl(tid >> 6), c = tid & 255, hf = tid >> 8;
     const int b = item / (SEQ / 32), t0 = (item % (SEQ / 32)) * 32;
-    const bf16_t* HB = (const bf16_t*)(a.ws + OFF_HB); bf16_t* Y = (bf16_t*)(a.ws + OFF_Y);
+    const bf16_t* HB = (const bf16_t*)(a->ws + OFF_HB); bf16_t* Y = (bf16_t*)(a->ws + OFF_Y);
     float* u = (float*)lds; float* y = u + 62 * 256;
     for (int e = tid; e < 62 * 32; e += NTHREADS) { const int r = e >> 5, c8 = e & 31, t = t0 - 15 + r; f32x4 o0 = {}, o1 = {};
         if (t >= 0 && t < SEQ) { const bf16_t* hp = HB + (size_t)(b * SEQ + t) * NHB + c8 * 8; const u32x4 av = *(const u32x4*)(hp + C_GLUA), gv = *(const u32x4*)(hp + C_GLUG);
@@ -214,10 +247,10 @@
             o1 = (f32x4){bflo(av.z) * sigmoidf_(bflo(gv.z)), bfhi(av.z) * sigmoidf_(bfhi(gv.z)), bflo(av.w) * sigmoidf_(bflo(gv.w)), bfhi(av.w) * sigmoidf_(bfhi(gv.w))}; }
         *(f32x4*)(u + r * 256 + c8 * 8) = o0; *(f32x4*)(u + r * 256 + c8 * 8 + 4) = o1; }
     float w[31];
-    const float* cw = a.in[I_CW] + (size_t)layer * 31 * 256;
+    const float* cw = a->in[I_CW] + (size_t)layer * 31 * 256;
 #pragma unroll
     for (int k = 0; k < 31; ++k) w[k] = cw[k * 256 + c];
-    const float bias = a.in[I_CB][layer * 256 + c];
+    const float bias = a->in[I_CB][layer * 256 + c];
     __syncthreads();
     { float acc[16];
 #pragma unroll
@@ -230,7 +263,7 @@
 #pragma unroll
       for (int i = 0; i < 16; ++i) y[(hf * 16 + i) * 256 + c] = acc[i]; }
     __syncthreads();
-    const f32x4 lg = *(const f32x4*)(a.in[I_CLG] + layer * 256 + 4 * lane), lb = *(const f32x4*)(a.in[I_CLB] + layer * 256 + 4 * lane);
+    const f32x4 lg = *(const f32x4*)(a->in[I_CLG] + layer * 256 + 4 * lane), lb = *(const f32x4*)(a->in[I_CLB] + layer * 256 + 4 * lane);
 #pragma unroll
     for (int i = 0; i < 4; ++i) { const int tt = wave * 4 + i; f32x4 v = *(const f32x4*)(y + tt * 256 + 4 * lane);
         const float mu = wave_sum((v.x + v.y) + (v.z + v.w)) * (1.f / 256); v = v - mu;
@@ -241,10 +274,10 @@
     __syncthreads();
 }
 constexpr int PD_LD = 264;
-DEVI void pool_item(const Args& a, unsigned char* lds, int layer, int item) {
+DEVI void pool_item(KArgs a, unsigned char* lds, int layer, int item) {
     const int tid = launder_tid(), lane = tid & 63, wave = rfl(tid >> 6), c = tid & 255, hf = tid >> 8;
     const int b = item / (SEQ / 32), t0 = (item % (SEQ / 32)) * 32;
-    const bf16_t* HB = (const bf16_t*)(a.ws + OFF_HB); bf16_t* Y = (bf16_t*)(a.ws + OFF_Y);
+    const bf16_t* HB = (const bf16_t*)(a->ws + OFF_HB); bf16_t* Y = (bf16_t*)(a->ws + OFF_Y);
     float* u = (float*)lds; bf16_t* ds = (bf16_t*)(u + 48 * 256);
     for (int e = tid; e < 48 * 32; e += NTHREADS) { const int r = e >> 5, c8 = e & 31, t = t0 - 8 + r; f32x4 o0 = {}, o1 = {};
         if (t >= 0 && t < SEQ) { const u32x4 v = *(const u32x4*)(HB + (size_t)(b * SEQ + t) * NHB + C_PIN + c8 * 8);
@@ -256,21 +289,21 @@
           float s = 0.f; for (int p = lo; p < hi; ++p) s += u[(p - t0 + 8) * 256 + c];
           ds[tt * PD_LD + c] = (bf16_t)f2bf(s / (float)(hi - lo) - u[(tt + 8) * 256 + c]); } }
     __syncthreads();
-    { const int g = wave >> 1, et = wave & 1, r32 = lane & 31, hi = lane >> 5; const bf16_t* PWT = (const bf16_t*)(a.ws + OFF_PWT);
+    { const int g = wave >> 1, et = wave & 1, r32 = lane & 31, hi = lane >> 5; const bf16_t* PWT = (const bf16_t*)(a->ws + OFF_PWT);
       f32x16 acc = {};
 #pragma unroll
       for (int ks = 0; ks < 4; ++ks) { const bf16x8 af = *(const bf16x8*)(PWT + (size_t)(g * 64 + et * 32 + r32) * 64 + ks * 16 + hi * 8), bfr = *(const bf16x8*)(ds + r32 * PD_LD + g * 64 + ks * 16 + hi * 8); acc = mfma32(af, bfr, acc); }
-      const float* psp = a.in[I_PS] + layer * 256 + g * 64 + et * 32 + 4 * hi; bf16_t* yp = Y + (size_t)(b * SEQ + t0 + r32) * D + 768 + g * 64 + et * 32 + 4 * hi;
+      const float* psp = a->in[I_PS] + layer * 256 + g * 64 + et * 32 + 4 * hi; bf16_t* yp = Y + (size_t)(b * SEQ + t0 + r32) * D + 768 + g * 64 + et * 32 + 4 * hi;
 #pragma unroll
       for (int g4 = 0; g4 < 4; ++g4) { const f32x4 ps = *(const f32x4*)(psp + 8 * g4); u32x2 w; w.x = pk2(acc[4 * g4] * ps[0], acc[4 * g4 + 1] * ps[1]); w.y = pk2(acc[4 * g4 + 2] * ps[2], acc[4 * g4 + 3] * ps[3]); *(u32x2*)(yp + 8 * g4) = w; } }
     __syncthreads();
 }
 DEVI int crow(int r, int hi) { return (r & 3) + 8 * (r >> 2) + 4 * hi; }
 constexpr int KS_LD = 72, VT_LD = 388;
-DEVI void attn_item(const Args& a, unsigned char* lds, int layer, int item) {
+DEVI void attn_item(KArgs a, unsigned char* lds, int layer, int item) {
     const int tid = launder_tid(), lane = tid & 63, wave = rfl(tid >> 6);
     const int b = item / (2 * NAB), kv = (item / NAB) & 1, n = item % NAB;
-    const bf16_t* HB = (const bf16_t*)(a.ws + OFF_HB); bf16_t* Y = (bf16_t*)(a.ws + OFF_Y); const float* rope = (const float*)(a.ws + OFF_ROPE);
+    const bf16_t* HB = (const bf16_t*)(a->ws + OFF_HB); bf16_t* Y = (bf16_t*)(a->ws + OFF_Y); const float* rope = (const float*)(a->ws + OFF_ROPE);
     bf16_t* Ks = (bf16_t*)lds; bf16_t* Vt = Ks + 384 * KS_LD;
     const int kbase = n * 128 - 128;
     for (int e = tid; e < 384 * 8; e += NTHREADS) { const int wr = e >> 3, c8 = e & 7, kpos = kbase + wr;
@@ -299,7 +332,7 @@
           u32x4 o = (u32x4){pk2(v[0] * 0.125f, v[1] * 0.125f), pk2(v[2] * 0.125f, v[3] * 0.125f), pk2(v[4] * 0.125f, v[5] * 0.125f), pk2(v[6] * 0.125f, v[7] * 0.125f)};
           qf[ds] = __builtin_bit_cast(bf16x8, o); } }
     __syncthreads();
-    float m2 = a.in[I_SINK][layer * 4 + hq] * LOG2E, l_own = hi ? 0.f : 1.f;
+    float m2 = a->in[I_SINK][layer * 4 + hq] * LOG2E, l_own = hi ? 0.f : 1.f;
     f32x16 o0 = {}, o1 = {};
     for (int kt = 0; kt < 9; ++kt) {
         const int wb = q0l + 32 * kt, kpos0 = kbase + wb;
@@ -340,9 +373,9 @@
         *(u32x2*)(yp + 8 * g4) = w0; *(u32x2*)(yp + 32 + 8 * g4) = w1; }
     __syncthreads();
 }
-DEVI void gla_prep(const Args& a, int layer, const bf16_t* hrow0, int h, int t, bool act, float* tot4  , float (&bcum)[16], float& total) {
+DEVI void gla_prep(KArgs a, int layer, const bf16_t* hrow0, int h, int t, bool act, float* tot4  , float (&bcum)[16], float& total) {
     const int d = t & 31, dir = (t >> 5) & 1, seg = t >> 6;
-    const float bu = a.in[I_BUP][(size_t)layer * 256 + dir * 128 + h * 32 + d];
+    const float bu = a->in[I_BUP][(size_t)layer * 256 + dir * 128 + h * 32 + d];
     float lg[16];
     const bf16_t* zp = hrow0 + (size_t)(seg * 16) * NHB + C_Z + dir * 128 + h * 32 + d;
 #pragma unroll
@@ -372,12 +405,12 @@
         for (int q = 0; q < 4; ++q) { Vt[(c8 * 8 + 2 * q) * GVT_LD + j] = (bf16_t)(vw[q] & 0xffffu); Vt[(c8 * 8 + 2 * q + 1) * GVT_LD + j] = (bf16_t)(vw[q] >> 16); } }
 }
 constexpr int GX_HALF = 9216 + 9216 + 1024;
-DEVI void gla_x_pair(const Args& a, unsigned char* lds, int layer, int pair) {
+DEVI void gla_x_pair(KArgs a, unsigned char* lds, int layer, int pair) {
     const int tid = launder_tid(), lane = tid & 63, wave = rfl(tid >> 6), hf = wave >> 2, t = tid & 255, w4 = wave & 3;
     constexpr int N_GX = BATCH * NCH * 4;
     const int item = pair * 2 + hf; const bool act = item < N_GX; const int it_ = act ? item : 0;
     const int h = it_ & 3, c = (it_ >> 2) % NCH, b = it_ / (4 * NCH);
-    const bf16_t* hrow0 = (const bf16_t*)(a.ws + OFF_HB) + (size_t)(b * SEQ + c * 64) * NHB;
+    const bf16_t* hrow0 = (const bf16_t*)(a->ws + OFF_HB) + (size_t)(b * SEQ + c * 64) * NHB;
     unsigned char* base = lds + hf * GX_HALF;
     bf16_t* Kht = (bf16_t*)base; bf16_t* Vt = (bf16_t*)(base + 9216); float* tot4 = (float*)(base + 18432);
     float bc[16], total;
@@ -389,18 +422,18 @@
       for (int q = 0; q < 8; ++q) { const float k0 = act ? bf2f(kp[(size_t)(2 * q) * NHB]) : 0.f, k1 = act ? bf2f(kp[(size_t)(2 * q + 1) * NHB]) : 0.f;
           w[q] = pk2(k0 * ex2((total - bc[2 * q]) * LOG2E), k1 * ex2((total - bc[2 * q + 1]) * LOG2E)); }
       u32x4* dst = (u32x4*)(Kht + (dir * 32 + d) * GVT_LD + seg * 16); dst[0] = (u32x4){w[0], w[1], w[2], w[3]}; dst[1] = (u32x4){w[4], w[5], w[6], w[7]};
-      if (seg == 0 && act) ((float*)(a.ws + OFF_GD))[((size_t)((b * 4 + h) * 2 + dir) * NCH + c) * 32 + d] = ex2(total * LOG2E); }
+      if (seg == 0 && act) ((float*)(a->ws + OFF_GD))[((size_t)((b * 4 + h) * 2 + dir) * NCH + c) * 32 + d] = ex2(total * LOG2E); }
     __syncthreads();
     { const int et = w4 & 1, dir = w4 >> 1, r32 = lane & 31, hi = lane >> 5; f32x16 u = {};
 #pragma unroll
       for (int ks = 0; ks < 4; ++ks) { const bf16x8 af = *(const bf16x8*)(Vt + (et * 32 + r32) * GVT_LD + ks * 16 + hi * 8), bfr = *(const bf16x8*)(Kht + (dir * 32 + r32) * GVT_LD + ks * 16 + hi * 8); u = mfma32(af, bfr, u); }
-      if (act) { float* gu = (float*)(a.ws + OFF_GU) + ((size_t)((b * 4 + h) * 2 + dir) * NCH + c) * 2048;
+      if (act) { float* gu = (float*)(a->ws + OFF_GU) + ((size_t)((b * 4 + h) * 2 + dir) * NCH + c) * 2048;
 #pragma unroll
           for (int r = 0; r < 16; ++r) gu[(et * 32 + crow(r, hi)) * 32 + r32] = u[r]; } }
     __syncthreads();
 }
-DEVI void gla_scan(const Args& a) {
-    float* GU = (float*)(a.ws + OFF_GU); const float* GD = (const float*)(a.ws + OFF_GD);
+DEVI void gla_scan(KArgs a) {
+    float* GU = (float*)(a->ws + OFF_GU); const float* GD = (const float*)(a->ws + OFF_GD);
     constexpr int TOTAL = BATCH * 4 * 2 * 2048, UNR = (NCH % 16 == 0) ? 16 : 4;
     const int tid = launder_tid(); if (tid >= 128) return;
     for (int eid = blockIdx.x * 128 + tid; eid < TOTAL; eid += gridDim.x * 128) {
@@ -413,18 +446,18 @@
     }
 }
 constexpr int GZ_HALF = 10240 + 10240 + 9216 + 10240 + 1024 + 512;
-DEVI void gla_z_pair(const Args& a, unsigned char* lds, int layer, int pair) {
+DEVI void gla_z_pair(KArgs a, unsigned char* lds, int layer, int pair) {
     const int tid = launder_tid(), lane = tid & 63, wave = rfl(tid >> 6), hf = wave >> 2, t = tid & 255, w4 = wave & 3;
     constexpr int N_GZ = BATCH * NCH * 4;
     const int item = pair * 2 + hf; const bool act = item < N_GZ; const int it_ = act ? item : 0;
     const int h = it_ & 3, c = (it_ >> 2) % NCH, b = it_ / (4 * NCH);
-    const bf16_t* hrow0 = (const bf16_t*)(a.ws + OFF_HB) + (size_t)(b * SEQ + c * 64) * NHB;
+    const bf16_t* hrow0 = (const bf16_t*)(a->ws + OFF_HB) + (size_t)(b * SEQ + c * 64) * NHB;
     unsigned char* base = lds + hf * GZ_HALF;
     bf16_t* Qs = (bf16_t*)base; bf16_t* Ks = (bf16_t*)(base + 10240); bf16_t* Vt = (bf16_t*)(base + 20480); bf16_t* St = (bf16_t*)(base + 29696);
     float* tot4 = (float*)(base + 39936); float* rsum = (float*)(base + 40960);
     float bc[16], total;
     gla_stage_vt(hrow0, h, t, act, Vt);
-    { const float* GU = (const float*)(a.ws + OFF_GU);
+    { const float* GU = (const float*)(a->ws + OFF_GU);
       for (int e4 = t; e4 < 1024; e4 += 256) { const int dir = e4 >> 9, ed = (e4 & 511) * 4, e = ed >> 5, d0 = ed & 31;
           f32x4 s = {}; if (act) s = *(const f32x4*)(GU + ((size_t)((b * 4 + h) * 2 + dir) * NCH + c) * 2048 + ed);
           u32x2 w; w.x = pk2(s[0], s[1]); w.y = pk2(s[2], s[3]); *(u32x2*)(St + (dir * 64 + e) * GQ_LD + d0) = w; } }
@@ -469,8 +502,8 @@
     if (hi == 0) rsum[et * 64 + itl * 32 + r32] = ss;
     __syncthreads();
     if (act) { const int il = itl * 32 + r32; const float rstd = rsqf_((rsum[il] + rsum[64 + il]) * (1.f / 64.f) + EPS);
-        const bf16_t* grp = hrow0 + (size_t)il * NHB + C_GR + h * 64 + et * 32 + 4 * hi; const float* ngp = a.in[I_GNG] + layer * 256 + h * 64 + et * 32 + 4 * hi;
-        bf16_t* yp = (bf16_t*)(a.ws + OFF_Y) + (size_t)(b * SEQ + c * 64 + il) * D + 256 + h * 64 + et * 32 + 4 * hi;
+        const bf16_t* grp = hrow0 + (size_t)il * NHB + C_GR + h * 64 + et * 32 + 4 * hi; const float* ngp = a->in[I_GNG] + layer * 256 + h * 64 + et * 32 + 4 * hi;
+        bf16_t* yp = (bf16_t*)(a->ws + OFF_Y) + (size_t)(b * SEQ + c * 64 + il) * D + 256 + h * 64 + et * 32 + 4 * hi;
 #pragma unroll
         for (int g4 = 0; g4 < 4; ++g4) { const u32x2 gw = *(const u32x2*)(grp + 8 * g4); const f32x4 ng = *(const f32x4*)(ngp + 8 * g4);
             u32x2 w; w.x = pk2(o[4 * g4] * rstd * ng[0] * siluf_(bflo(gw.x)), o[4 * g4 + 1] * rstd * ng[1] * siluf_(bfhi(gw.x)));
@@ -478,7 +511,7 @@
             *(u32x2*)(yp + 8 * g4) = w; } }
     __syncthreads();
 }
-DEVI void phase_mix1(const Args& a, unsigned char* lds, int layer) {
+DEVI void phase_mix1(KArgs a, unsigned char* lds, int layer) {
     constexpr int N_ATT = BATCH * 2 * NAB, N_CONV = BATCH * (SEQ / 32), N_POOL = N_CONV, N_GXP = BATCH * NCH * 4 / 2, N_ALL = N_ATT + N_CONV + N_POOL + N_GXP;
     for (int it = blockIdx.x; it < N_ALL; it += gridDim.x) { int r = it;
         if (r < N_ATT) { for (int q_ = 0; q_ < (REP_ITEM == 0 ? 2 : 1); ++q_) attn_item(a, lds, layer, r); continue; } r -= N_ATT;
@@ -486,7 +519,7 @@
         if (r < N_POOL) { for (int q_ = 0; q_ < (REP_ITEM == 2 ? 2 : 1); ++q_) pool_item(a, lds, layer, r); continue; } r -= N_POOL;
         for (int q_ = 0; q_ < (REP_ITEM == 3 ? 2 : 1); ++q_) gla_x_pair(a, lds, layer, r); }
 }
-DEVI void phase_mix3(const Args& a, unsigned char* lds, int layer) {
+DEVI void phase_mix3(KArgs a, unsigned char* lds, int layer) {
     constexpr int N_GZP = BATCH * NCH * 4 / 2;
     for (int it = blockIdx.x; it < N_GZP; it += gridDim.x) for (int q_ = 0; q_ < (REP_ITEM == 4 ? 2 : 1); ++q_) gla_z_pair(a, lds, layer, it);
 }
@@ -496,7 +529,7 @@
 DEVI int lds_byte(int r, int c) { const int st = (r >> 4) * 2 + (c >> 5), rr = r & 15, cc = c & 31, ob = rr * 64 + cc * 2; return st * 1024 + (ob ^ (((ob >> 9) & 1) << 5)); }
 DEVI void stage_rc(int b, int& R, int& C) { const int st = b / 1024, sb = b % 1024, swz = sb ^ (((sb >> 9) & 1) << 5); R = (st >> 1) * 16 + swz / 64; C = (st & 1) * 32 + (swz % 64) / 2; }
 DEVI int perm32(int rho) { const int n = rho >> 4, i = rho & 15; return 8 * (i >> 2) + 4 * n + (i & 3); }
-struct Unit { int pm, pn, br; };
+typedef pg8_unit_fwd Unit;
 struct Gemm { const bf16_t* A; const bf16_t* Bt; int K, lda, ldb; size_t a_br, b_br; };
 struct StaticOrder {
     int nM, nN, nwg, G, c;
@@ -507,22 +540,23 @@
         const int nig = WGM * nN, gid = wgid / nig, fm = gid * WGM, gsz = (nM - fm) < WGM ? (nM - fm) : WGM;
         u.pm = fm + ((wgid % nig) % gsz); u.pn = (wgid % nig) / gsz; u.br = 0; return true;
     }
-    DEVM bool next(int i, Unit& u) const { return tile((long)i * G + c, u); }
+    typedef Unit unit_t;
+    DEVM bool next(int i, Unit& u) const { u.ui = i; return tile((long)i * G + c, u); }
 };
 struct BranchOrder : StaticOrder {
-    DEVM bool next(int i, Unit& u) const { if (!tile((long)(i >> 2) * G + c, u)) return false; u.br = i & 3; return true; }
+    DEVM bool next(int i, Unit& u) const { u.ui = i; if (!tile((long)(i >> 2) * G + c, u)) return false; u.br = i & 3; return true; }
 };
 template <int ACT  > struct EpiBf16 {
     static constexpr bool PERM = true;
-    bf16_t* O; int ldc;
+    bf16_t* O; int ldc; const float* tab;
     DEVM void operator()(const f32x4 (&acc)[2][2][4][2], const Unit& u, int wr, int wc, int fr, int fq) const {
         const int row0 = u.pm * BM + wr * 64 + fr, col0 = u.pn * BM + wc * 32 + 8 * fq;
 #pragma unroll
         for (int ai = 0; ai < 2; ++ai)
 #pragma unroll
-            for (int m = 0; m < 4; ++m) { bf16_t* rowp = O + (size_t)(row0 + ai * HALF + m * 16) * ldc + col0;
-#pragma unroll
-                for (int bj = 0; bj < 2; ++bj) { f32x4 v0 = acc[ai][bj][m][0], v1 = acc[ai][bj][m][1];
+            for (int m = 0; m < 4; ++m) { bf16_t* rowp = O + (size_t)(row0 + ai * HALF + m * 16) * ldc + col0; const float rs = tab[u.ui * 256 + ai * HALF + wr * 64 + m * 16 + fr];
+#pragma unroll
+                for (int bj = 0; bj < 2; ++bj) { f32x4 v0 = acc[ai][bj][m][0] * rs, v1 = acc[ai][bj][m][1] * rs;
                     if (ACT == 1) {
 #pragma unroll
                         for (int q = 0; q < 4; ++q) { v0[q] = sigmoidf_(v0[q]); v1[q] = sigmoidf_(v1[q]); } }
@@ -554,6 +588,24 @@
                 asm volatile("" ::: "memory");
 #endif
             }
+    }
+};
+struct EpiResNorm {
+    static constexpr bool PERM = false;
+    const float* base; float* out; bf16_t* xb; float* part;
+    DEVM void operator()(const f32x4 (&acc)[2][2][4][2], const Unit& u, int wr, int wc, int fr, int fq) const {
+        const int row0 = u.pm * BM + wr * 64 + fr, col0 = u.pn * BM + wc * 32 + 4 * fq;
+#pragma unroll
+        for (int ai = 0; ai < 2; ++ai)
+#pragma unroll
+            for (int m = 0; m < 4; ++m) { const size_t row = (size_t)(row0 + ai * HALF + m * 16), off = row * D + col0; float ss = 0.f;
+#pragma unroll
+                for (int bj = 0; bj < 2; ++bj)
+#pragma unroll
+                    for (int n = 0; n < 2; ++n) { const f32x4 x = *(const f32x4*)(base + off + bj * HALF + n * 16) + acc[ai][bj][m][n]; *(f32x4*)(out + off + bj * HALF + n * 16) = x;
+                        u32x2 w; w.x = pk2(x[0], x[1]); w.y = pk2(x[2], x[3]); *(u32x2*)(xb + off + bj * HALF + n * 16) = w; ss += (x[0] * x[0] + x[1] * x[1]) + (x[2] * x[2] + x[3] * x[3]); }
+                ss += __shfl_xor(ss, 16); ss += __shfl_xor(ss, 32);
+                if (fq == 0) part[row * 16 + u.pn * 4 + wc] = ss; }
     }
 };
 struct EpiResF32 {
@@ -733,60 +785,59 @@
     __syncthreads();
 }
 constexpr int LDS_BYTES = 147456;
+constexpr int RTAB_OFF = 131072 + 1024;
 constexpr int LDSCTL_OFF = 131072 + 320;
-__global__ void __launch_bounds__(NTHREADS, 2) mega_fwd(Args a) {
+__global__ void __launch_bounds__(NTHREADS, 2) mega_fwd(Args a_) {
     extern __shared__ __attribute__((aligned(16))) unsigned char lds[];
     __attribute__((address_space(3))) unsigned char* lds3 = (__attribute__((address_space(3))) unsigned char*)lds;
-    unsigned char* ws = a.ws;
-    bf16_t* XN = (bf16_t*)(ws + OFF_XN); bf16_t* Yb = (bf16_t*)(ws + OFF_Y); bf16_t* HB = (bf16_t*)(ws + OFF_HB); bf16_t* Gb = (bf16_t*)(ws + OFF_G); bf16_t* UP = (bf16_t*)(ws + OFF_UP);
-    const bf16_t* WIN_T = (const bf16_t*)(ws + OFF_WIN); const bf16_t* WBR_T = (const bf16_t*)(ws + OFF_WBR); const bf16_t* WOUT_T = (const bf16_t*)(ws + OFF_WOUT);
-    const bf16_t* WUP_T = (const bf16_t*)(ws + OFF_WUP); const bf16_t* WDN_T = (const bf16_t*)(ws + OFF_WDN);
     const int G = gridDim.x, bid = blockIdx.x;
-    const int lo = a.ph_lo, hi = a.ph_hi;
+    const int lo = a_.ph_lo, hi = a_.ph_hi;
     volatile LAS unsigned* MISC = (volatile LAS unsigned*)(lds3 + LDSCTL_OFF);
     if (threadIdx.x < 16) MISC[threadIdx.x] = 0u;
     __syncthreads();
-    XcdBarrier bar; bar.bar = (unsigned*)(ws + OFF_CTL) + 4096; bar.x = 0; bar.st = nullptr;
-    if (hi - lo > 1) bar = xcd_barrier_post((unsigned*)(ws + OFF_CTL) + 4096, MISC + 8);
+    XcdBarrier bar; { KArgs a = kargs(); unsigned* bw = (unsigned*)(a->ws + OFF_CTL) + 4096; bar.bar = bw; bar.x = 0; bar.st = nullptr;
+        if (hi - lo > 1) bar = xcd_barrier_post(bw, MISC + 8); }
 #define SEAM(p) do { if (lo <= (p) && (p) + 1 < hi) xcd_barrier(bar); } while (0)
 #define IN_PH(p) ((((PH_MASK) >> ((p) % PH_PER_LAYER + ((p) == PH_FINAL ? PH_PER_LAYER : 0))) & 1) && lo <= (p) && (p) < hi)
+#define REPS(k) for (int rep_ = 0; rep_ < (REP_KIND == (k) ? 2 : 1); ++rep_)
+#define WSP(T, off) ((T*)(a->ws + (off)))
+    float* rtab = (float*)(lds + RTAB_OFF);
 #pragma unroll
     for (int layer = 0; layer < NLAYER; ++layer) {
         const int pb = layer * PH_PER_LAYER;
-        const float* xin = layer == 0 ? a.in[I_X] : a.out;
-        for (int rep_ = 0; rep_ < (REP_KIND == PH_WCONV ? 2 : 1); ++rep_) if (IN_PH(pb + PH_WCONV)) phase_wconv(a, lds, layer);
+        REPS(PH_WCONV) if (IN_PH(pb + PH_WCONV)) { KArgs a = kargs(); phase_wconv(a, lds, layer); if (layer == 0) phase_x_to_bf16(a->in[I_X], WSP(bf16_t, OFF_XN), WSP(float, OFF_PART)); }
         SEAM(pb + PH_WCONV);
-        for (int rep_ = 0; rep_ < (REP_KIND == PH_NORM1 ? 2 : 1); ++rep_) if (IN_PH(pb + PH_NORM1)) phase_rmsnorm_bf16(xin, a.in[I_NMG] + layer * D, XN);
-        SEAM(pb + PH_NORM1);
-        for (int rep_ = 0; rep_ < (REP_KIND == PH_GEMM_IN ? 2 : 1); ++rep_) if (IN_PH(pb + PH_GEMM_IN)) { pg8::Gemm g{XN, WIN_T, D, D, D, 0, 0}; pg8::StaticOrder S; S.init(M, NHB, G, bid); pg8::EpiBf16<0> E{HB, NHB};
-            pg8::gemm_phase<pg8::EpiBf16<0>, pg8::StaticOrder>(lds3, g, S, E); }
+        REPS(PH_GEMM_IN) if (IN_PH(pb + PH_GEMM_IN)) { KArgs a = kargs(); pg8::Gemm g{WSP(bf16_t, OFF_XN), WSP(bf16_t, OFF_WIN), D, D, D, 0, 0}; pg8::StaticOrder S; S.init(M, NHB, G, bid); pg8::EpiBf16<0> E{WSP(bf16_t, OFF_HB), NHB, rtab};
+            prep_rstd(S, WSP(float, OFF_PART), rtab); pg8::gemm_phase<pg8::EpiBf16<0>, pg8::StaticOrder>(lds3, g, S, E); }
         SEAM(pb + PH_GEMM_IN);
-        for (int rep_ = 0; rep_ < (REP_KIND == PH_MIX1 ? 2 : 1); ++rep_) if (IN_PH(pb + PH_MIX1)) phase_mix1(a, lds, layer);
+        REPS(PH_MIX1) if (IN_PH(pb + PH_MIX1)) phase_mix1(kargs(), lds, layer);
         SEAM(pb + PH_MIX1);
-        for (int rep_ = 0; rep_ < (REP_KIND == PH_MIX2 ? 2 : 1); ++rep_) if (IN_PH(pb + PH_MIX2)) gla_scan(a);
+        if (IN_PH(pb + PH_MIX2)) gla_scan(kargs());
         SEAM(pb + PH_MIX2);
-        for (int rep_ = 0; rep_ < (REP_KIND == PH_MIX3 ? 2 : 1); ++rep_) if (IN_PH(pb + PH_MIX3)) phase_mix3(a, lds, layer);
+        REPS(PH_MIX3) if (IN_PH(pb + PH_MIX3)) phase_mix3(kargs(), lds, layer);
         SEAM(pb + PH_MIX3);
-        for (int rep_ = 0; rep_ < (REP_KIND == PH_GEMM_G ? 2 : 1); ++rep_) if (IN_PH(pb + PH_GEMM_G)) { pg8::Gemm g{XN, WIN_T + (size_t)NHB * D, D, D, D, 0, 0}; pg8::StaticOrder S; S.init(M, NGATE, G, bid); pg8::EpiBf16<1> E{Gb, NGATE};
-            pg8::gemm_phase<pg8::EpiBf16<1>, pg8::StaticOrder>(lds3, g, S, E); }
+        REPS(PH_GEMM_G) if (IN_PH(pb + PH_GEMM_G)) { KArgs a = kargs(); pg8::Gemm g{WSP(bf16_t, OFF_XN), WSP(bf16_t, OFF_WIN) + (size_t)NHB * D, D, D, D, 0, 0}; pg8::StaticOrder S; S.init(M, NGATE, G, bid); pg8::EpiBf16<1> E{WSP(bf16_t, OFF_G), NGATE, rtab};
+            prep_rstd(S, WSP(float, OFF_PART), rtab); pg8::gemm_phase<pg8::EpiBf16<1>, pg8::StaticOrder>(lds3, g, S, E); }
         SEAM(pb + PH_GEMM_G);
-        for (int rep_ = 0; rep_ < (REP_KIND == PH_GEMM_M ? 2 : 1); ++rep_) if (IN_PH(pb + PH_GEMM_M)) { pg8::Gemm g{Yb, WBR_T, 256, D, 256, 256, (size_t)D * 256}; pg8::BranchOrder S; S.init(M, D, G, bid); pg8::EpiMerge E{XN, Gb};
+        REPS(PH_GEMM_M) if (IN_PH(pb + PH_GEMM_M)) { KArgs a = kargs(); pg8::Gemm g{WSP(bf16_t, OFF_Y), WSP(bf16_t, OFF_WBR), 256, D, 256, 256, (size_t)D * 256}; pg8::BranchOrder S; S.init(M, D, G, bid); pg8::EpiMerge E{WSP(bf16_t, OFF_XN), WSP(bf16_t, OFF_G)};
             pg8::gemm_phase<pg8::EpiMerge, pg8::BranchOrder>(lds3, g, S, E); }
         SEAM(pb + PH_GEMM_M);
-        for (int rep_ = 0; rep_ < (REP_KIND == PH_GEMM_O ? 2 : 1); ++rep_) if (IN_PH(pb + PH_GEMM_O)) { pg8::Gemm g{XN, WOUT_T, D, D, D, 0, 0}; pg8::StaticOrder S; S.init(M, D, G, bid); pg8::EpiResF32 E{xin, a.out};
-            pg8::gemm_phase<pg8::EpiResF32, pg8::StaticOrder>(lds3, g, S, E); }
+        for (int rep_ = 0; rep_ < ((REP_KIND == PH_GEMM_O && layer == 0) ? 3 : 1); ++rep_) if (IN_PH(pb + PH_GEMM_O)) { KArgs a = kargs(); pg8::Gemm g{WSP(bf16_t, OFF_XN), WSP(bf16_t, OFF_WOUT), D, D, D, 0, 0}; pg8::StaticOrder S; S.init(M, D, G, bid);
+            pg8::EpiResNorm E{layer == 0 ? a->in[I_X] : a->out, a->out, WSP(bf16_t, OFF_Y), WSP(float, OFF_PART)};
+            pg8::gemm_phase<pg8::EpiResNorm, pg8::StaticOrder>(lds3, g, S, E); }
         SEAM(pb + PH_GEMM_O);
-        for (int rep_ = 0; rep_ < (REP_KIND == PH_NORM2 ? 2 : 1); ++rep_) if (IN_PH(pb + PH_NORM2)) phase_rmsnorm_bf16(a.out, a.in[I_NFG] + layer * D, XN);
-        SEAM(pb + PH_NORM2);
-        for (int rep_ = 0; rep_ < (REP_KIND == PH_GEMM_U ? 2 : 1); ++rep_) if (IN_PH(pb + PH_GEMM_U)) { pg8::Gemm g{XN, WUP_T, D, D, D, 0, 0}; pg8::StaticOrder S; S.init(M, DFF, G, bid); pg8::EpiBf16<2> E{UP, DFF};
-            pg8::gemm_phase<pg8::EpiBf16<2>, pg8::StaticOrder>(lds3, g, S, E); }
+        REPS(PH_GEMM_U) if (IN_PH(pb + PH_GEMM_U)) { KArgs a = kargs(); pg8::Gemm g{WSP(bf16_t, OFF_Y), WSP(bf16_t, OFF_WUP), D, D, D, 0, 0}; pg8::StaticOrder S; S.init(M, DFF, G, bid); pg8::EpiBf16<2> E{WSP(bf16_t, OFF_UP), DFF, rtab};
+            prep_rstd(S, WSP(float, OFF_PART), rtab); pg8::gemm_phase<pg8::EpiBf16<2>, pg8::StaticOrder>(lds3, g, S, E); }
         SEAM(pb + PH_GEMM_U);
-        for (int rep_ = 0; rep_ < (REP_KIND == PH_GEMM_D ? 2 : 1); ++rep_) if (IN_PH(pb + PH_GEMM_D)) { pg8::Gemm g{UP, WDN_T, DFF, DFF, DFF, 0, 0}; pg8::StaticOrder S; S.init(M, D, G, bid); pg8::EpiResF32 E{a.out, a.out};
-            pg8::gemm_phase<pg8::EpiResF32, pg8::StaticOrder>(lds3, g, S, E); }
+        if (IN_PH(pb + PH_GEMM_D)) { KArgs a = kargs(); pg8::Gemm g{WSP(bf16_t, OFF_UP), WSP(bf16_t, OFF_WDN), DFF, DFF, DFF, 0, 0}; pg8::StaticOrder S; S.init(M, D, G, bid);
+            pg8::EpiResNorm E{a->out, a->out, WSP(bf16_t, OFF_XN), WSP(float, OFF_PART)};
+            pg8::gemm_phase<pg8::EpiResNorm, pg8::StaticOrder>(lds3, g, S, E); }
         SEAM(pb + PH_GEMM_D);
     }
-    if (IN_PH(PH_FINAL)) phase_rmsnorm_f32_inplace(a.out, a.in[I_FNG]);
+    if (IN_PH(PH_FINAL)) { KArgs a = kargs(); phase_rmsnorm_f32_inplace(a->out, a->in[I_FNG]); }
 #undef IN_PH
+#undef REPS
+#undef WSP
 #undef SEAM
 }
 
```

Result: no change. 1.679 ms (-1.4%).
